# Kernel optimization log

Measured on AMD Instinct MI355X. Metric: run time of the kernel, lower is better.

## Reference

```python
"""Hybrid diffusion / flow-matching backbone: DEPTH post-norm (DeepNorm) layers over an un-noised
context prefix plus a flattened latent grid, with adaLN shift/scale/gate conditioning.

Even layers: one combined input projection feeding two parallel head groups,
  A = centred short gated convolution (4 channel groups, 256 ch) and
  B = bidirectional RWKV-7 time mixing (12 heads x 64),
  concatenated into one output projection.
Odd layers: one combined input projection feeding
  C = differential attention with 2-D axial rotary on latent tokens (6 heads, q/k 2x64, v 128) and
  D = chunked spatial-gating MLP (4 groups x 64 ch, 128-position chunks),
  concatenated into one output projection.
Every layer: expert-choice routed SwiGLU mixture (16 experts, capacity 2n/16 per routed set).

Inputs:  x (BATCH, SEQ, D_MODEL), c (BATCH, D_MODEL), ctx (BATCH, CTX_LEN, D_MODEL), c_ctx (D_MODEL,), parameters.
Output:  latent stream (BATCH, SEQ, D_MODEL).
"""
import math
import jax, jax.numpy as jnp
from jax import lax

D_MODEL = 1024
BATCH = 4
SEQ = 8192
DEPTH = 4

GRID_W = 64
CTX_LEN = 256
N_EVEN = (DEPTH + 1) // 2
N_ODD = DEPTH // 2

D_CONV = 256
CONV_WIDTH = 3
RWKV_HEADS = 12
RWKV_HD = 64
D_RWKV = RWKV_HEADS * RWKV_HD
LORA_DECAY = 64
LORA_A = 64
LORA_G = 128
RWKV_COLS = 3 * D_RWKV + 2 * LORA_DECAY + 2 * LORA_A + LORA_G
D_IN_EVEN = 3 * D_CONV + RWKV_COLS
DECAY_SCALE = math.exp(-0.5)
GN_EPS = 64e-5
DIFF_HEADS = 6
DIFF_HD = 64
DIFF_VD = 2 * DIFF_HD
D_DIFF = DIFF_HEADS * DIFF_VD
AXIS_DIM = DIFF_HD // 2
ROPE_BASE = 10000.0
Q_BLOCK = 128
GMLP_GROUPS = 4
D_GMLP = 256
GMLP_GD = D_GMLP // GMLP_GROUPS
GMLP_CHUNK = 128
D_IN_ODD = 3 * D_DIFF + 2 * D_GMLP
N_EXPERTS = 16
EC_FACTOR = 2
D_EXPERT = 2048
ALPHA = (2.0 * DEPTH) ** 0.25
BETA = (8.0 * DEPTH) ** -0.25
LN_EPS = 1e-5
RMS_EPS = 1e-5


def layer_norm(x, g, b, eps=LN_EPS):
    xf = x.astype(jnp.float32)
    mu = jnp.mean(xf, axis=-1, keepdims=True)
    var = jnp.mean(jnp.square(xf - mu), axis=-1, keepdims=True)
    return ((xf - mu) * lax.rsqrt(var + eps)).astype(x.dtype) * g + b


def rms_norm(x, g):
    xf = x.astype(jnp.float32)
    return (xf * lax.rsqrt(jnp.mean(jnp.square(xf), axis=-1, keepdims=True) + RMS_EPS)).astype(x.dtype) * g


def shift_prev(u):
    return jnp.pad(u, ((0, 0), (1, 0), (0, 0)))[:, :-1]


def shift_next(u):
    return jnp.pad(u, ((0, 0), (0, 1), (0, 0)))[:, 1:]


def short_conv_mixer(p, conv_w):
    """p (B,T,3*D_CONV) -> (B,T,D_CONV): Bg * conv3(Cg * xin), centred depthwise width-3 conv."""
    bg, cg, xin = jnp.split(p, 3, axis=-1)
    u = cg * xin
    return bg * (conv_w[0] * shift_prev(u) + conv_w[1] * u + conv_w[2] * shift_next(u))


def rwkv_features(p, shift_mu, decay_up, decay_0, a_up, a_0, g_up, k_xi, k_alpha):
    """p (B,T,RWKV_COLS) -> r,kk,v (B,T,H,K); w,a,k_rep (B,T,2,H,K) per direction; g (B,T,D_RWKV)."""
    B, T, _ = p.shape
    H, K = RWKV_HEADS, RWKV_HD
    p = p + shift_mu * (0.5 * (shift_prev(p) + shift_next(p)) - p)
    r, k, v, dd, da, dg = jnp.split(
        p, [D_RWKV, 2 * D_RWKV, 3 * D_RWKV, 3 * D_RWKV + 2 * LORA_DECAY,
            3 * D_RWKV + 2 * LORA_DECAY + 2 * LORA_A], axis=-1)
    dd = dd.reshape(B, T, 2, LORA_DECAY)
    da = da.reshape(B, T, 2, LORA_A)
    w = jnp.exp(-DECAY_SCALE * jax.nn.sigmoid(decay_0 + jnp.einsum("btdr,drc->btdc", jnp.tanh(dd), decay_up)))
    a = jax.nn.sigmoid(a_0 + jnp.einsum("btdr,drc->btdc", da, a_up))
    g = jax.nn.sigmoid(dg) @ g_up
    kk = (k * k_xi).reshape(B, T, H, K)
    kk = kk * lax.rsqrt(jnp.sum(jnp.square(kk.astype(jnp.float32)), axis=-1, keepdims=True) + 1e-12).astype(kk.dtype)
    w = w.reshape(B, T, 2, H, K)
    a = a.reshape(B, T, 2, H, K)
    k_rep = k.reshape(B, T, 1, H, K) * (1.0 + (a - 1.0) * k_alpha.reshape(H, K))
    return (r.reshape(B, T, H, K), w, kk, a, k_rep, v.reshape(B, T, H, K), g)


def wkv_scan(s0, feats, d, reverse):
    """Generalised delta-rule scan of direction d. s0 (B,H,V,K) float32 -> (final state, y (B,T,H,V))."""
    r, w, kk, a, k_rep, v, _ = feats

    def step(s, inp):
        r_t, w_t, kk_t, a_t, k_t, v_t = inp
        sa = jnp.einsum("bhvk,bhk->bhv", s, kk_t)
        s = (s * w_t[:, :, None, :] - sa[..., None] * (kk_t * a_t)[:, :, None, :]
             + v_t[..., None] * k_t[:, :, None, :])
        return s, jnp.einsum("bhvk,bhk->bhv", s, r_t)

    xs = tuple(jnp.swapaxes(z, 0, 1).astype(jnp.float32)
               for z in (r, w[:, :, d], kk, a[:, :, d], k_rep[:, :, d], v))
    s_final, ys = lax.scan(step, s0, xs, reverse=reverse)
    return s_final, jnp.swapaxes(ys, 0, 1)


def rwkv_output(y, feats, r_bonus, gn_g, gn_b):
    r, _, _, _, k_rep, v, g = feats
    B, T = r.shape[:2]
    H, K = RWKV_HEADS, RWKV_HD
    yn = layer_norm(y.astype(r.dtype), gn_g.reshape(H, K), gn_b.reshape(H, K), eps=GN_EPS)
    bonus = jnp.sum(r * jnp.mean(k_rep, axis=2) * r_bonus.reshape(H, K), axis=-1, keepdims=True) * v
    return g * (yn + bonus).reshape(B, T, D_RWKV)


def rwkv_mixer(pc, px, shift_mu, decay_up, decay_0, a_up, a_0, g_up, k_xi, k_alpha,
               r_bonus, gn_g, gn_b, ctx_out):
    fc = rwkv_features(pc, shift_mu, decay_up, decay_0, a_up, a_0, g_up, k_xi, k_alpha)
    fx = rwkv_features(px, shift_mu, decay_up, decay_0, a_up, a_0, g_up, k_xi, k_alpha)
    B = px.shape[0]
    y_c, y_x = [], []
    for d, rev in ((0, False), (1, True)):
        s0 = jnp.zeros((B, RWKV_HEADS, RWKV_HD, RWKV_HD), jnp.float32)
        s_ctx, yc_d = wkv_scan(s0, fc, d, rev)
        _, yx_d = wkv_scan(s_ctx, fx, d, rev)
        y_c.append(yc_d)
        y_x.append(yx_d)
    out_x = rwkv_output(y_x[0] + y_x[1], fx, r_bonus, gn_g, gn_b)
    out_c = rwkv_output(y_c[0] + y_c[1], fc, r_bonus, gn_g, gn_b) if ctx_out else None
    return out_c, out_x


def even_mixer(hc, hx, w_in, w_out, conv_w, shift_mu, decay_up, decay_0, a_up, a_0, g_up,
               k_xi, k_alpha, r_bonus, gn_g, gn_b, ctx_out):
    px = hx @ w_in
    pc = hc @ (w_in if ctx_out else w_in[:, 3 * D_CONV:])
    rw_c_in = pc[..., 3 * D_CONV:] if ctx_out else pc
    rw_c, rw_x = rwkv_mixer(rw_c_in, px[..., 3 * D_CONV:], shift_mu, decay_up, decay_0, a_up, a_0,
                            g_up, k_xi, k_alpha, r_bonus, gn_g, gn_b, ctx_out)
    yx = jnp.concatenate([short_conv_mixer(px[..., :3 * D_CONV], conv_w), rw_x], axis=-1) @ w_out
    yc = None
    if ctx_out:
        yc = jnp.concatenate([short_conv_mixer(pc[..., :3 * D_CONV], conv_w), rw_c], axis=-1) @ w_out
    return yc, yx


def axial_rope_tables(T):
    rows = T // GRID_W
    row = jnp.repeat(jnp.arange(rows), GRID_W).astype(jnp.float32)
    col = jnp.tile(jnp.arange(GRID_W), rows).astype(jnp.float32)
    inv = ROPE_BASE ** (-jnp.arange(0, AXIS_DIM, 2, dtype=jnp.float32) / AXIS_DIM)
    ang_r = row[:, None] * inv
    ang_c = col[:, None] * inv
    return jnp.cos(ang_r), jnp.sin(ang_r), jnp.cos(ang_c), jnp.sin(ang_c)


def rotate(x, cos, sin):
    x1, x2 = jnp.split(x, 2, axis=-1)
    cos = cos[None, :, None, None, :].astype(x.dtype)
    sin = sin[None, :, None, None, :].astype(x.dtype)
    return jnp.concatenate([x1 * cos - x2 * sin, x1 * sin + x2 * cos], axis=-1)


def axial_rope(x, tables):
    cr, sr, cc, sc = tables
    return jnp.concatenate([rotate(x[..., :AXIS_DIM], cr, sr), rotate(x[..., AXIS_DIM:], cc, sc)], axis=-1)


def diff_attn(q, k, v, lam):
    """q (B,H,2,Q,dh), k (B,H,2,L,dh), v (B,H,L,2dh) -> (B,H,Q,2dh)."""
    s = jnp.einsum("bhmqd,bhmkd->bhmqk", q, k).astype(jnp.float32) * (DIFF_HD ** -0.5)
    p = jax.nn.softmax(s, axis=-1)
    pd = (p[:, :, 0] - lam * p[:, :, 1]).astype(v.dtype)
    return jnp.einsum("bhqk,bhkv->bhqv", pd, v)


def diff_attention_mixer(qc, kc, vc, qx, kx, vx, lam_q1, lam_k1, lam_q2, lam_k2, subln_g, lam_init):
    B, T, _ = qx.shape
    tables = axial_rope_tables(T)

    def split_qk(z):
        return z.reshape(B, z.shape[1], DIFF_HEADS, 2, DIFF_HD)

    def to_bhm(z):
        return jnp.transpose(z, (0, 2, 3, 1, 4))

    def v_heads(z):
        return jnp.transpose(z.reshape(B, z.shape[1], DIFF_HEADS, DIFF_VD), (0, 2, 1, 3))

    def head_norm(o):
        return (rms_norm(o, subln_g) * (1.0 - lam_init)).reshape(B, o.shape[1], D_DIFF)

    lam = (jnp.exp(jnp.sum(lam_q1 * lam_k1).astype(jnp.float32))
           - jnp.exp(jnp.sum(lam_q2 * lam_k2).astype(jnp.float32)) + lam_init)
    kc_h, vc_h = to_bhm(split_qk(kc)), v_heads(vc)
    qx_h = to_bhm(axial_rope(split_qk(qx), tables))
    k_all = jnp.concatenate([kc_h, to_bhm(axial_rope(split_qk(kx), tables))], axis=3)
    v_all = jnp.concatenate([vc_h, v_heads(vx)], axis=2)
    nb = T // Q_BLOCK
    q_blocks = jnp.moveaxis(qx_h.reshape(B, DIFF_HEADS, 2, nb, Q_BLOCK, DIFF_HD), 3, 0)
    o_blocks = lax.map(lambda qb: diff_attn(qb, k_all, v_all, lam), q_blocks)
    out_x = head_norm(jnp.transpose(o_blocks, (1, 0, 3, 2, 4)).reshape(B, T, DIFF_HEADS, DIFF_VD))
    out_c = None
    if qc is not None:
        o_c = diff_attn(to_bhm(split_qk(qc)), kc_h, vc_h, lam)
        out_c = head_norm(jnp.transpose(o_c, (0, 2, 1, 3)))
    return out_c, out_x


def chunk_gmlp(p, ln_g, ln_b, ws, bs):
    """p (B,T,2*D_GMLP) -> (B,T,D_GMLP): u * (W_s v + b) within 128-position chunks, per channel group."""
    B, T, _ = p.shape
    u, v = jnp.split(jax.nn.gelu(p, approximate=False), 2, axis=-1)
    v = layer_norm(v, ln_g, ln_b).reshape(B, T // GMLP_CHUNK, GMLP_CHUNK, GMLP_GROUPS, GMLP_GD)
    mixed = jnp.einsum("gpq,bnqgc->bnpgc", ws, v) + jnp.transpose(bs)[None, None, :, :, None]
    return u * mixed.reshape(B, T, D_GMLP)


def odd_mixer(hc, hx, w_in, w_out, lam_q1, lam_k1, lam_q2, lam_k2, subln_g,
              gmlp_ln_g, gmlp_ln_b, gmlp_ws, gmlp_bs, lam_init, ctx_out):
    px = hx @ w_in
    qx, kx, vx, gx = jnp.split(px, [D_DIFF, 2 * D_DIFF, 3 * D_DIFF], axis=-1)
    if ctx_out:
        qc, kc, vc, gc = jnp.split(hc @ w_in, [D_DIFF, 2 * D_DIFF, 3 * D_DIFF], axis=-1)
    else:
        kc, vc = jnp.split(hc @ w_in[:, D_DIFF:3 * D_DIFF], 2, axis=-1)
        qc, gc = None, None
    att_c, att_x = diff_attention_mixer(qc, kc, vc, qx, kx, vx, lam_q1, lam_k1, lam_q2, lam_k2,
                                        subln_g, lam_init)
    yx = jnp.concatenate([att_x, chunk_gmlp(gx, gmlp_ln_g, gmlp_ln_b, gmlp_ws, gmlp_bs)], axis=-1) @ w_out
    yc = None
    if ctx_out:
        yc = jnp.concatenate([att_c, chunk_gmlp(gc, gmlp_ln_g, gmlp_ln_b, gmlp_ws, gmlp_bs)], axis=-1) @ w_out
    return yc, yx


def expert_choice_ffn(h, w_router, w_e1, w_e3, w_e2):
    """h (B,T,D): each sample's set of T tokens is routed on its own; expert e picks top-C tokens."""
    B, T, _ = h.shape
    cap = EC_FACTOR * T // N_EXPERTS
    aff = jax.nn.softmax(jnp.einsum("btd,de->bte", h, w_router).astype(jnp.float32), axis=-1)
    gate, idx = lax.top_k(jnp.swapaxes(aff, 1, 2), cap)
    b_idx = jnp.arange(B)[:, None, None]
    xs = h[b_idx, idx]
    hid = jax.nn.silu(jnp.einsum("becd,edf->becf", xs, w_e1)) * jnp.einsum("becd,edf->becf", xs, w_e3)
    ye = jnp.einsum("becf,efd->becd", hid, w_e2) * gate[..., None].astype(h.dtype)
    return jnp.zeros_like(h).at[b_idx, idx].add(ye)


def setup_inputs(seed: int = 0) -> dict:
    key = jax.random.key(seed)
    D = D_MODEL
    specs = [
        ("x", (BATCH, SEQ, D), "n", 0.0, 1.0),
        ("c", (BATCH, D), "n", 0.0, 1.0),
        ("ctx", (BATCH, CTX_LEN, D), "n", 0.0, 1.0),
        ("c_ctx", (D,), "n", 0.0, 1.0),
        ("w_mod", (DEPTH, D, 6 * D), "n", 0.0, 0.5 * D ** -0.5),
        ("b_mod", (DEPTH, 6 * D), "n", 0.0, 0.02),
        ("ln_g", (DEPTH, 2, D), "n", 1.0, 0.02),
        ("ln_b", (DEPTH, 2, D), "n", 0.0, 0.02),
        ("even_w_in", (N_EVEN, D, D_IN_EVEN), "n", 0.0, D ** -0.5),
        ("even_w_out", (N_EVEN, D_CONV + D_RWKV, D), "n", 0.0, BETA * (D_CONV + D_RWKV) ** -0.5),
        ("conv_w", (N_EVEN, CONV_WIDTH, D_CONV), "n", 0.0, CONV_WIDTH ** -0.5),
        ("shift_mu", (N_EVEN, RWKV_COLS), "u", 0.0, 1.0),
        ("decay_up", (N_EVEN, 2, LORA_DECAY, D_RWKV), "n", 0.0, 0.1 * LORA_DECAY ** -0.5),
        ("decay_0", (N_EVEN, 2, D_RWKV), "n", 0.0, 1.0),
        ("a_up", (N_EVEN, 2, LORA_A, D_RWKV), "n", 0.0, 0.5 * LORA_A ** -0.5),
        ("a_0", (N_EVEN, 2, D_RWKV), "n", 0.0, 1.0),
        ("g_up", (N_EVEN, LORA_G, D_RWKV), "n", 0.0, LORA_G ** -0.5),
        ("k_xi", (N_EVEN, D_RWKV), "n", 0.85, 0.05),
        ("k_alpha", (N_EVEN, D_RWKV), "n", 1.0, 0.05),
        ("r_bonus", (N_EVEN, D_RWKV), "n", 0.0, 0.1),
        ("gn_g", (N_EVEN, D_RWKV), "n", 1.0, 0.02),
        ("gn_b", (N_EVEN, D_RWKV), "n", 0.0, 0.02),
        ("odd_w_in", (N_ODD, D, D_IN_ODD), "n", 0.0, D ** -0.5),
        ("odd_w_out", (N_ODD, D_DIFF + D_GMLP, D), "n", 0.0, BETA * (D_DIFF + D_GMLP) ** -0.5),
        ("lam_q1", (N_ODD, DIFF_HD), "n", 0.0, 0.1),
        ("lam_k1", (N_ODD, DIFF_HD), "n", 0.0, 0.1),
        ("lam_q2", (N_ODD, DIFF_HD), "n", 0.0, 0.1),
        ("lam_k2", (N_ODD, DIFF_HD), "n", 0.0, 0.1),
        ("subln_g", (N_ODD, DIFF_VD), "n", 1.0, 0.02),
        ("gmlp_ln_g", (N_ODD, D_GMLP), "n", 1.0, 0.02),
        ("gmlp_ln_b", (N_ODD, D_GMLP), "n", 0.0, 0.02),
        ("gmlp_ws", (N_ODD, GMLP_GROUPS, GMLP_CHUNK, GMLP_CHUNK), "n", 0.0, 0.5 * GMLP_CHUNK ** -0.5),
        ("gmlp_bs", (N_ODD, GMLP_GROUPS, GMLP_CHUNK), "n", 1.0, 0.1),
        ("w_router", (DEPTH, D, N_EXPERTS), "n", 0.0, D ** -0.5),
        ("w_e1", (DEPTH, N_EXPERTS, D, D_EXPERT), "n", 0.0, D ** -0.5),
        ("w_e3", (DEPTH, N_EXPERTS, D, D_EXPERT), "n", 0.0, D ** -0.5),
        ("w_e2", (DEPTH, N_EXPERTS, D_EXPERT, D), "n", 0.0, BETA * D_EXPERT ** -0.5),
    ]
    keys = jax.random.split(key, len(specs))
    out = {}
    for i, (name, shape, kind, centre, scale) in enumerate(specs):
        if kind == "u":
            sample = jax.random.uniform(keys[i], shape, jnp.float32)
        else:
            sample = jax.random.normal(keys[i], shape, jnp.float32)
        out[name] = centre + scale * sample
    return out


def reference(x, c, ctx, c_ctx, w_mod, b_mod, ln_g, ln_b, even_w_in, even_w_out, conv_w, shift_mu,
              decay_up, decay_0, a_up, a_0, g_up, k_xi, k_alpha, r_bonus, gn_g, gn_b,
              odd_w_in, odd_w_out, lam_q1, lam_k1, lam_q2, lam_k2, subln_g, gmlp_ln_g, gmlp_ln_b,
              gmlp_ws, gmlp_bs, w_router, w_e1, w_e3, w_e2):
    for l in range(DEPTH):
        ctx_out = l < DEPTH - 1
        i = l // 2
        mod_x = jax.nn.silu(c) @ w_mod[l] + b_mod[l]
        mod_c = jax.nn.silu(c_ctx) @ w_mod[l] + b_mod[l]
        sh_m, sc_m, g_m, sh_f, sc_f, g_f = jnp.split(mod_x[:, None, :], 6, axis=-1)
        csh_m, csc_m, cg_m, csh_f, csc_f, cg_f = jnp.split(mod_c, 6)
        hx = x * (1.0 + sc_m) + sh_m
        hc = ctx * (1.0 + csc_m) + csh_m
        if l % 2 == 0:
            yc, yx = even_mixer(hc, hx, even_w_in[i], even_w_out[i], conv_w[i], shift_mu[i],
                                decay_up[i], decay_0[i], a_up[i], a_0[i], g_up[i], k_xi[i],
                                k_alpha[i], r_bonus[i], gn_g[i], gn_b[i], ctx_out)
        else:
            lam_init = 0.8 - 0.6 * math.exp(-0.3 * l)
            yc, yx = odd_mixer(hc, hx, odd_w_in[i], odd_w_out[i], lam_q1[i], lam_k1[i], lam_q2[i],
                               lam_k2[i], subln_g[i], gmlp_ln_g[i], gmlp_ln_b[i], gmlp_ws[i],
                               gmlp_bs[i], lam_init, ctx_out)
        x = layer_norm(ALPHA * x + g_m * yx, ln_g[l, 0], ln_b[l, 0])
        x = layer_norm(ALPHA * x + g_f * expert_choice_ffn(x * (1.0 + sc_f) + sh_f, w_router[l],
                                                           w_e1[l], w_e3[l], w_e2[l]),
                       ln_g[l, 1], ln_b[l, 1])
        if ctx_out:
            ctx = layer_norm(ALPHA * ctx + cg_m * yc, ln_g[l, 0], ln_b[l, 0])
            ctx = layer_norm(ALPHA * ctx + cg_f * expert_choice_ffn(ctx * (1.0 + csc_f) + csh_f, w_router[l],
                                                                    w_e1[l], w_e3[l], w_e2[l]),
                             ln_g[l, 1], ln_b[l, 1])
    return x
```

## Files before the change

kernel.hip:

```cpp
#include <hip/hip_runtime.h>
#include <cstdio>
#include <cstdint>
#include <cmath>

#ifndef MK_MULTI
#define MK_MULTI 0
#endif
#ifndef CHUNKED_SCAN
#define CHUNKED_SCAN 1
#endif

#define GAS __attribute__((address_space(1)))
#define LAS __attribute__((address_space(3)))
typedef unsigned short bf16_t;
typedef short bf16x8 __attribute__((ext_vector_type(8)));
typedef float f32x4 __attribute__((ext_vector_type(4)));
typedef float f32x2 __attribute__((ext_vector_type(2)));
typedef float f32x16 __attribute__((ext_vector_type(16)));
typedef unsigned u32x4 __attribute__((ext_vector_type(4)));
typedef unsigned u32x2 __attribute__((ext_vector_type(2)));
typedef __bf16 bf16x2_t __attribute__((ext_vector_type(2)));

constexpr int NB = 4, TT = 8192, DM = 1024, NLAT = NB * TT, CTXL = 256, NCTX = NB * CTXL, MROWS = NLAT + NCTX;
constexpr int DEPTH = 4;
constexpr int D_CONV = 256, RW_H = 12, RW_K = 64, D_RWKV = 768, RWKV_COLS = 2688, D_IN_EVEN = 3456, D_IN_EVEN_PAD = 3584;
constexpr int D_DIFF = 768, D_GMLP = 256, D_IN_ODD = 2816;
constexpr int NEXP = 16, D_EXP = 2048, CAP_L = 1024, CAP_C = 32, ESLOTS = 4352;
constexpr int P_LD = 3584;
constexpr int LORA_K = 384, LORA_N = 3840;
constexpr int LKEYS = CTXL + TT;
constexpr float ALPHA_DN = 1.6817928305074290f;
constexpr float DECAY_SCALE = 0.6065306597126334f;
constexpr float GN_EPS = 64e-5f, LN_EPS = 1e-5f, RMS_EPS = 1e-5f;
constexpr float QSCALE = 0.125f * 1.4426950408889634f;

constexpr size_t al256(size_t x) { return (x + 255) & ~(size_t)255; }
constexpr size_t WS_CTL = 0;
constexpr size_t CTL_BYTES = 65536;
constexpr size_t WS_MOD = WS_CTL + CTL_BYTES;
constexpr size_t WS_ROPE = WS_MOD + al256((size_t)DEPTH * 5 * 6144 * 4);
constexpr size_t WS_WIN = WS_ROPE + 32768;
constexpr size_t WS_WOUT = WS_WIN + (size_t)D_IN_EVEN_PAD * DM * 2;
constexpr size_t WS_WLORA = WS_WOUT + (size_t)DM * DM * 2;
constexpr size_t WS_WE13 = WS_WLORA + (size_t)LORA_N * LORA_K * 2;
constexpr size_t WE13_BYTES = (size_t)NEXP * 4096 * DM * 2, WE2_BYTES = (size_t)NEXP * DM * D_EXP * 2;
constexpr size_t WS_WE2 = WS_WE13 + 2 * WE13_BYTES;
constexpr size_t WS_X = WS_WE2 + 2 * WE2_BYTES;
constexpr size_t WS_H = WS_X + (size_t)MROWS * DM * 4;
constexpr size_t WS_A2 = WS_H + (size_t)MROWS * DM * 2;
constexpr size_t WS_P = WS_A2 + (size_t)MROWS * DM * 2;
constexpr size_t WS_AFF = WS_P + (size_t)MROWS * P_LD * 2;
constexpr size_t WS_SLOT = WS_AFF + (size_t)MROWS * 16 * 4;
constexpr size_t WS_IDX = WS_SLOT + (size_t)MROWS * 16 * 4;
constexpr size_t WS_GATE = WS_IDX + al256((size_t)NEXP * ESLOTS * 4);
constexpr size_t WS_R2 = WS_GATE + al256((size_t)NEXP * ESLOTS * 4);
constexpr int SC_REC = 1408, SC_ROW = 12 * SC_REC, SC_W = 0, SC_R = 512, SC_KK = 640, SC_V = 768, SC_B = 896, SC_KR = 1024;
constexpr size_t WS_SCN = WS_R2;
constexpr size_t WS_G = WS_SCN + (size_t)MROWS * SC_ROW;
constexpr size_t WS_LIN = WS_G + (size_t)MROWS * 768 * 2;
constexpr int CS_L = 64, CS_NCH = LKEYS / CS_L, CS_UNITS = NB * RW_H * 2;
constexpr size_t WS_CHK = WS_LIN + (size_t)MROWS * 384 * 2;
constexpr size_t WS_EVEN_END = WS_CHK + (size_t)CS_UNITS * CS_NCH * 32768;
constexpr size_t WS_Y = WS_P;
constexpr size_t WS_Q = WS_R2;
constexpr size_t WS_KA = WS_Q + (size_t)MROWS * 768 * 2;
constexpr size_t WS_VT = WS_KA + (size_t)NB * LKEYS * 768 * 2;
constexpr size_t WS_HID = WS_R2;
constexpr size_t WS_YE = WS_HID + (size_t)NEXP * ESLOTS * D_EXP * 2;
constexpr size_t WS_END = WS_EVEN_END;
static_assert(WS_END <= (size_t)2147483648ull, "workspace over 2 GiB");
static_assert((size_t)2 * MROWS * 768 * 4 <= (size_t)MROWS * P_LD * 2, "Y aliases P");
static_assert(WS_YE + (size_t)NEXP * ESLOTS * DM * 2 <= WS_END, "moe region");

constexpr int LDS_BYTES = 147456;
constexpr int LDS_MISC = 140 * 1024;
constexpr int LDS_PTAB = LDS_MISC + 256;
constexpr int NWAVES = 8, NTHR = 512;

__device__ __forceinline__ unsigned f2bf(float f) { unsigned u = __float_as_uint(f); return (u + 0x7fffu + ((u >> 16) & 1u)) >> 16; }
__device__ __forceinline__ unsigned pk2(float lo, float hi) { f32x2 v = {lo, hi}; bf16x2_t b = __builtin_convertvector(v, bf16x2_t); return __builtin_bit_cast(unsigned, b); }
__device__ __forceinline__ float bflo(unsigned u) { return __uint_as_float(u << 16); }
__device__ __forceinline__ float bfhi(unsigned u) { return __uint_as_float(u & 0xffff0000u); }
__device__ __forceinline__ float bf2f(bf16_t b) { return __uint_as_float((unsigned)b << 16); }
__device__ __forceinline__ float sigmoidf_(float x) { return 1.f / (1.f + __expf(-x)); }
__device__ __forceinline__ float wave_sum(float v) {
#pragma unroll
    for (int o = 1; o < 64; o <<= 1) v += __shfl_xor(v, o);
    return v;
}
__device__ __forceinline__ float sum16(float v) {
#pragma unroll
    for (int o = 1; o < 16; o <<= 1) v += __shfl_xor(v, o);
    return v;
}
__device__ __forceinline__ f32x4 ld4bf_(const void* p) { const u32x2 u = *(const u32x2*)p; return (f32x4){bflo(u.x), bfhi(u.x), bflo(u.y), bfhi(u.y)}; }
__device__ __forceinline__ void st4bf_(void* p, f32x4 v) { u32x2 o; o.x = pk2(v[0], v[1]); o.y = pk2(v[2], v[3]); *(u32x2*)p = o; }
__device__ __forceinline__ float max3f(float a, float b, float c) { float r; asm("v_max3_f32 %0, %1, %2, %3" : "=v"(r) : "v"(a), "v"(b), "v"(c)); return r; }
__device__ __forceinline__ int crow(int r, int hi) { return (r & 3) + 8 * (r >> 2) + 4 * hi; }
__device__ __forceinline__ float gelu_erf(float x) { return 0.5f * x * (1.f + erff(x * 0.70710678118654752f)); }

#define XB_TMO      128
#define XB_XCNT(j)  (256  + 64 * (j))
#define XB_XSUB(j)  (1280 + 64 * (j))
#define XB_XGEN(j)  (2304 + 64 * (j))
#define XB_TOP      3328
#define XB_TOPGEN   3392
#define XCD_BAR_WORDS 3456
#define XB_SPIN_CAP (1u << 20)

__device__ __forceinline__ unsigned xb_ld(unsigned* p)              { return __hip_atomic_load(p, __ATOMIC_RELAXED, __HIP_MEMORY_SCOPE_AGENT); }
__device__ __forceinline__ unsigned xb_add(unsigned* p, unsigned v) { return __hip_atomic_fetch_add(p, v, __ATOMIC_RELAXED, __HIP_MEMORY_SCOPE_AGENT); }
__device__ __forceinline__ unsigned xb_xcc_id() { return (unsigned)__builtin_amdgcn_s_getreg((3 << 11) | 20) & 0xFu; }
#define XB_SPIN(cond, bar) do { unsigned _sp = 0; while (cond) { __builtin_amdgcn_s_sleep(1); \
    if ((++_sp & 255u) == 0u) { if (xb_ld(&(bar)[XB_TMO])) break; if (_sp > XB_SPIN_CAP) { atomicAdd(&(bar)[XB_TMO], 1u); break; } } } } while (0)

struct XcdBarrier { unsigned* bar; unsigned x; volatile LAS unsigned* st; };

__device__ __forceinline__ XcdBarrier xcd_barrier_post(unsigned* bar, volatile LAS unsigned* st) {
    XcdBarrier b; b.bar = bar; b.x = xb_xcc_id(); b.st = st;
    if (threadIdx.x == 0) (void)xb_add(&bar[XB_XCNT(b.x)], 1u);
    return b;
}
__device__ __forceinline__ void xcd_barrier_complete(unsigned* bar, unsigned x, unsigned& nloc, unsigned& nx) {
    const unsigned G = gridDim.x * gridDim.y * gridDim.z;
    unsigned sum, cnt, mine, sp = 0u;
    for (;;) {
        sum = 0u; cnt = 0u; mine = 0u;
#pragma unroll
        for (unsigned j = 0; j < 16; ++j) { const unsigned c = xb_ld(&bar[XB_XCNT(j)]); sum += c; cnt += (c > 0u) ? 1u : 0u; mine = (j == x) ? c : mine; }
        if (sum == G) break;
        __builtin_amdgcn_s_sleep(1);
        if ((++sp & 255u) == 0u) { if (xb_ld(&bar[XB_TMO])) break; if (sp > XB_SPIN_CAP) { atomicAdd(&bar[XB_TMO], 1u); break; } }
    }
    nloc = mine > 0u ? mine : 1u; nx = cnt > 0u ? cnt : 1u;
}
__device__ __forceinline__ void xcd_barrier(const XcdBarrier& b) {
    asm volatile("s_waitcnt vmcnt(0)" ::: "memory");
    __syncthreads();
    if (threadIdx.x == 0) {
        unsigned* bar = b.bar;
        __builtin_amdgcn_s_waitcnt(0);
        unsigned nloc = b.st[0], nx = b.st[1];
        if (nloc == 0u) { xcd_barrier_complete(bar, b.x, nloc, nx); b.st[0] = nloc; b.st[1] = nx; }
        const unsigned old = xb_add(&bar[XB_XSUB(b.x)], 1u);
        const unsigned gen = old / nloc;
        if (old + 1u == (gen + 1u) * nloc) {
            __builtin_amdgcn_fence(__ATOMIC_RELEASE, "agent");
            asm volatile("s_waitcnt vmcnt(0)" ::: "memory");
            const unsigned og = xb_add(&bar[XB_TOP], 1u);
            const unsigned tg = og / nx;
            if (og + 1u == (tg + 1u) * nx) xb_add(&bar[XB_TOPGEN], 1u);
            else XB_SPIN(xb_ld(&bar[XB_TOPGEN]) == tg, bar);
            __builtin_amdgcn_fence(__ATOMIC_ACQUIRE, "agent");
            xb_add(&bar[XB_XGEN(b.x)], 1u);
            asm volatile("s_waitcnt vmcnt(0)" ::: "memory");
        } else {
            XB_SPIN(xb_ld(&bar[XB_XGEN(b.x)]) == gen, bar);
            __builtin_amdgcn_fence(__ATOMIC_ACQUIRE, "agent");
            asm volatile("s_waitcnt vmcnt(0)" ::: "memory");
        }
    }
    __syncthreads();
}

namespace pg8 {
constexpr int BM = 256, BK = 64, HALF = 128, HTB = HALF * BK * 2, STAGE_BYTES = 8 * HTB, NXCD = 8, WGM = 8;
__host__ __device__ __forceinline__ int lds_byte(int r, int c) { const int st = (r >> 4) * 2 + (c >> 5), rr = r & 15, cc = c & 31, ob = rr * 64 + cc * 2; return st * 1024 + (ob ^ (((ob >> 9) & 1) << 5)); }
__host__ __device__ __forceinline__ void stage_rc(int b, int& R, int& C) { const int st = b / 1024, sb = b % 1024, swz = sb ^ (((sb >> 9) & 1) << 5); R = (st >> 1) * 16 + swz / 64; C = (st & 1) * 32 + (swz % 64) / 2; }

struct Unit { int pm, pn, hf; };
struct Gemm { const bf16_t* A; const bf16_t* Bt; int K; };

template <int MODE> struct Order {
    static constexpr bool GATHER = (MODE == 1);
    int nM, nN, nwg, G, c; const int* idx; long bstride;
    __device__ __forceinline__ void init(int nM_, int nN_, int G_, int c_, const int* idx_, long bstride_) { nM = nM_; nN = nN_; nwg = nM * nN; G = G_; c = c_; idx = idx_; bstride = bstride_; }
    __device__ __forceinline__ bool next(int i, Unit& u) const {
        const long L = (long)i * G + c; if (L >= nwg) return false;
        int wgid = (int)L; { const int q = nwg / NXCD, r = nwg % NXCD, xcd = wgid % NXCD, off = wgid / NXCD; wgid = (xcd < r ? xcd * (q + 1) : r * (q + 1) + (xcd - r) * q) + off; }
        const int nig = WGM * nN, gid = wgid / nig, fm = gid * WGM, gsz = (nM - fm) < WGM ? (nM - fm) : WGM;
        u.pm = fm + ((wgid % nig) % gsz); u.pn = (wgid % nig) / gsz; u.hf = (MODE != 0 && (u.pm % 17) == 16) ? 1 : 0; return true;
    }
    __device__ __forceinline__ unsigned arow(const Unit& u, int r) const { if (MODE == 1) return (unsigned)idx[u.pm * BM + r]; return (unsigned)(u.pm * BM + r); }
    __device__ __forceinline__ long bbase(const Unit& u, int K) const { long o = (long)u.pn * BM * K; if (MODE != 0) o += (long)(u.pm / 17) * bstride; return o; }
};

template <int MODE> struct OrderExp {
    static constexpr bool GATHER = (MODE == 1);
    int nN, G, c0; const int* idx; long bstride;
    __device__ __forceinline__ void init(int nN_, int G_, int c_, const int* idx_, long bstride_) { nN = nN_; G = G_; c0 = c_; idx = idx_; bstride = bstride_; }
    __device__ __forceinline__ bool next(int i0, Unit& u) const {
        const int v = i0 * G + c0, i = v >> 8, c = v & 255;
        const int x = c & 7, slot = c >> 3, per = 32 / nN, nfull = 256 / (8 * per);
        if (i > nfull) return false;
        if (i < nfull) { u.pn = slot / per; const int f = (i * 8 + x) * per + (slot % per); u.pm = (f >> 4) * 17 + (f & 15); u.hf = 0; return true; }
        if (i == nfull && slot < 2 * nN) { u.pn = slot >> 1; u.pm = (x * 2 + (slot & 1)) * 17 + 16; u.hf = 1; return true; }
        return false;
    }
    __device__ __forceinline__ unsigned arow(const Unit& u, int r) const { if (MODE == 1) return (unsigned)idx[u.pm * BM + r]; return (unsigned)(u.pm * BM + r); }
    __device__ __forceinline__ long bbase(const Unit& u, int K) const { return (long)u.pn * BM * K + (long)(u.pm / 17) * bstride; }
};

template <class Epi, class Sched>
__device__ __forceinline__ void gemm_phase(LAS unsigned char* lds, const Gemm g, const Sched& S, const Epi& E) {
    int tid = threadIdx.x; asm volatile("" : "+v"(tid));
    const int wid = __builtin_amdgcn_readfirstlane(tid >> 6), wr = wid >> 2, wc = wid & 3;
    const int K = g.K, nt = K / BK;
    unsigned voffB[2];
    { const int lane = tid & 63, fr = lane & 15, fq = lane >> 4; (void)fr; (void)fq; }
#pragma unroll
    for (int i = 0; i < 2; ++i) { int R, Cc; stage_rc(tid * 16 + i * 8192, R, Cc); voffB[i] = (unsigned)(R * K + Cc) * 2u; }
    const size_t kstep = (size_t)(BK * 2);
    const size_t hstep = (size_t)HALF * K * 2;
    const unsigned ldsw = (unsigned)wid * 1024u;
    const int aoff = lds_byte(wr * 64 + (tid & 15), ((tid & 63) >> 4) * 8), boff = lds_byte(wc * 32 + (tid & 15), ((tid & 63) >> 4) * 8);
#define PG8_SA(b, h) (((b) * 2 + (h)) * HTB)
#define PG8_SB(b, h) ((4 + (b) * 2 + (h)) * HTB)
#define PG8_STAGE(bufoff, gbase, voff) do { _Pragma("unroll") for (int _i = 0; _i < 2; ++_i) \
        __builtin_amdgcn_global_load_lds((const unsigned*)((const char*)(gbase) + (voff)[_i]), (LAS unsigned*)(lds + (bufoff) + ldsw + _i * 8192), 16, 0, 0); } while (0)
#define PG8_LDA(dst, b, h) do { _Pragma("unroll") for (int m = 0; m < 4; ++m) _Pragma("unroll") for (int k = 0; k < 2; ++k) dst[m][k] = *(const LAS bf16x8*)(lds + PG8_SA(b, h) + aoff + m * 2048 + k * 1024); } while (0)
#define PG8_LDB(dst, b, h) do { _Pragma("unroll") for (int n = 0; n < 2; ++n) _Pragma("unroll") for (int k = 0; k < 2; ++k) dst[n][k] = *(const LAS bf16x8*)(lds + PG8_SB(b, h) + boff + n * 2048 + k * 1024); } while (0)
#define PG8_MMA(ai, bj, At, Bt) do { __builtin_amdgcn_s_setprio(1); _Pragma("unroll") for (int m = 0; m < 4; ++m) _Pragma("unroll") for (int n = 0; n < 2; ++n) _Pragma("unroll") for (int k = 0; k < 2; ++k) \
        acc[ai][bj][m][n] = __builtin_amdgcn_mfma_f32_16x16x32_bf16(Bt[n][k], At[m][k], acc[ai][bj][m][n], 0, 0, 0); __builtin_amdgcn_s_setprio(0); } while (0)
#define PG8_WAIT_V(n) asm volatile("s_waitcnt vmcnt(" #n ")" ::: "memory")
#define PG8_WAIT_L(n) asm volatile("s_waitcnt lgkmcnt(" #n ")" ::: "memory")
#define PG8_BAR __builtin_amdgcn_s_barrier()
#define PG8_SCHED __builtin_amdgcn_sched_barrier(0)
#define PG8_ROWOFFS(dst, u, tq) do { _Pragma("unroll") for (int _i = 0; _i < 2; ++_i) { int _R, _C; stage_rc((tq) * 16 + _i * 8192, _R, _C); _Pragma("unroll") for (int _h = 0; _h < 2; ++_h) dst[_h][_i] = (S.arow(u, _h * HALF + _R) * (unsigned)K + (unsigned)_C) * 2u; } } while (0)
    Unit cur, nxt; int ui = 0;
    if (!S.next(0, cur)) return;
    float zf = 0.f; asm volatile("" : "+v"(zf));
    f32x4 acc[2][2][4][2];
#pragma unroll
    for (int a = 0; a < 2; ++a)
#pragma unroll
        for (int b = 0; b < 2; ++b)
#pragma unroll
            for (int m = 0; m < 4; ++m)
#pragma unroll
                for (int n = 0; n < 2; ++n) acc[a][b][m][n] = (f32x4){zf, zf, zf, zf};
    bf16x8 At[4][2], B0[2][2], B1[2][2];
    unsigned vcur[2][2];
    if constexpr (Sched::GATHER) { PG8_ROWOFFS(vcur, cur, tid); }
    const char* const Ab = (const char*)g.A;
    const char* cA = Sched::GATHER ? Ab : Ab + (size_t)(unsigned)__builtin_amdgcn_readfirstlane((int)S.arow(cur, 0)) * K * 2;
#define PG8_STAGEA(bufoff, ptr, h) do { if constexpr (Sched::GATHER) { PG8_STAGE(bufoff, ptr, vcur[h]); } else { PG8_STAGE(bufoff, (ptr) + (h) * hstep, voffB); } } while (0)
    const char* cB = (const char*)g.Bt + (size_t)S.bbase(cur, K) * 2;
    PG8_STAGE(PG8_SB(0, 0), cB, voffB); PG8_STAGE(PG8_SB(0, 1), cB + hstep, voffB); PG8_STAGEA(PG8_SA(0, 0), cA, 0); PG8_STAGEA(PG8_SA(0, 1), cA, 1);
    if (wr == 1) PG8_BAR;
    PG8_WAIT_V(2); PG8_BAR;
    PG8_STAGE(PG8_SB(1, 0), cB + kstep, voffB); PG8_STAGEA(PG8_SA(1, 0), cA + kstep, 0); PG8_STAGE(PG8_SB(1, 1), cB + hstep + kstep, voffB);
    PG8_WAIT_V(6); PG8_BAR;
    for (;;) {
        const bool has_next = S.next(ui + 1, nxt);
        const char* nB = has_next ? (const char*)g.Bt + (size_t)S.bbase(nxt, K) * 2 : cB;
        const char* nA = (Sched::GATHER || !has_next) ? cA : Ab + (size_t)(unsigned)__builtin_amdgcn_readfirstlane((int)S.arow(nxt, 0)) * K * 2;
#pragma unroll 1
        for (int t = 0; t < nt; t += 2) {
            const bool last = (t == nt - 2);
            const char* a1 = cA + (size_t)(t + 1) * kstep;
            const char* a2 = last ? nA : cA + (size_t)(t + 2) * kstep; const char* b2 = last ? nB : cB + (size_t)(t + 2) * kstep;
            const char* a3 = a2 + kstep; const char* b3 = b2 + kstep;
            PG8_LDB(B0, 0, 0); PG8_LDB(B1, 0, 1); PG8_SCHED; PG8_LDA(At, 0, 0); PG8_STAGEA(PG8_SA(1, 1), a1, 1);
            PG8_WAIT_V(8); PG8_WAIT_L(0); PG8_BAR; PG8_MMA(0, 0, At, B0); PG8_MMA(0, 1, At, B1); PG8_BAR; PG8_SCHED;
            if constexpr (Sched::GATHER) { if (last && has_next) { int tq = tid; asm volatile("" : "+v"(tq)); PG8_ROWOFFS(vcur, nxt, tq); } }
            PG8_LDA(At, 0, 1); PG8_STAGE(PG8_SB(0, 0), b2, voffB); PG8_STAGE(PG8_SB(0, 1), b2 + hstep, voffB); PG8_STAGEA(PG8_SA(0, 0), a2, 0);
            PG8_WAIT_V(8); PG8_WAIT_L(0); PG8_BAR; if (!cur.hf) { PG8_MMA(1, 0, At, B0); PG8_MMA(1, 1, At, B1); } PG8_BAR; PG8_SCHED;
            PG8_LDB(B0, 1, 0); PG8_LDB(B1, 1, 1); PG8_SCHED; PG8_LDA(At, 1, 0); PG8_STAGEA(PG8_SA(0, 1), a2, 1);
            PG8_WAIT_V(8); PG8_WAIT_L(0); PG8_BAR; PG8_MMA(0, 0, At, B0); PG8_MMA(0, 1, At, B1); PG8_BAR; PG8_SCHED;
            PG8_LDA(At, 1, 1); PG8_STAGE(PG8_SB(1, 0), b3, voffB); PG8_STAGE(PG8_SB(1, 1), b3 + hstep, voffB); PG8_STAGEA(PG8_SA(1, 0), a3, 0);
            PG8_WAIT_V(8); PG8_WAIT_L(0); PG8_BAR; if (!cur.hf) { PG8_MMA(1, 0, At, B0); PG8_MMA(1, 1, At, B1); } PG8_BAR; PG8_SCHED;
        }
        if (wr == 0) PG8_BAR;
        { int tz = tid; asm volatile("" : "+v"(tz)); const int ln = tz & 63; E(acc, cur, wr, wc, ln & 15, ln >> 4); }
        if (!has_next) break;
#pragma unroll
        for (int a = 0; a < 2; ++a)
#pragma unroll
            for (int b = 0; b < 2; ++b)
#pragma unroll
                for (int m = 0; m < 4; ++m)
#pragma unroll
                    for (int n = 0; n < 2; ++n) acc[a][b][m][n] = (f32x4){zf, zf, zf, zf};
        cur = nxt; cB = nB; cA = nA; ++ui;
        if (wr == 1) PG8_BAR;
    }
    PG8_WAIT_V(0);
    PG8_BAR;
#undef PG8_SA
#undef PG8_SB
#undef PG8_STAGE
#undef PG8_LDA
#undef PG8_LDB
#undef PG8_MMA
#undef PG8_WAIT_V
#undef PG8_WAIT_L
#undef PG8_BAR
#undef PG8_SCHED
#undef PG8_ROWOFFS
#undef PG8_STAGEA
}

#define EPI_LOOP for (int ai = 0; ai < 2; ++ai) for (int m = 0; m < 4; ++m) for (int bj = 0; bj < 2; ++bj) for (int n = 0; n < 2; ++n)
struct EpiBf16 {
    bf16_t* O; int ldc;
    __device__ __forceinline__ void operator()(const f32x4 (&acc)[2][2][4][2], const Unit& u, int wr, int wc, int fr, int fq) const {
        const int row0 = u.pm * BM + wr * 64 + fr, col0 = u.pn * BM + wc * 32 + 4 * fq;
#pragma unroll
        for (int ai = 0; ai < 2; ++ai)
#pragma unroll
            for (int m = 0; m < 4; ++m) { bf16_t* rowp = O + (size_t)(row0 + ai * HALF + m * 16) * ldc + col0;
#pragma unroll
                for (int bj = 0; bj < 2; ++bj)
#pragma unroll
                    for (int n = 0; n < 2; ++n) { const f32x4 v = acc[ai][bj][m][n]; u32x2 o; o.x = pk2(v[0], v[1]); o.y = pk2(v[2], v[3]); *(u32x2*)(rowp + bj * HALF + n * 16) = o; } }
    }
};
struct EpiOdd {
    bf16_t* P; bf16_t* Q; bf16_t* KA; const float* rope;
    __device__ __forceinline__ void operator()(const f32x4 (&acc)[2][2][4][2], const Unit& u, int wr, int wc, int fr, int fq) const {
        const int row0 = u.pm * BM + wr * 64 + fr, col0 = u.pn * BM + wc * 32 + 4 * fq;
        if (u.pn >= 6) {
#pragma unroll
            for (int ai = 0; ai < 2; ++ai)
#pragma unroll
                for (int m = 0; m < 4; ++m) { bf16_t* rowp = P + (size_t)(row0 + ai * HALF + m * 16) * P_LD + col0;
#pragma unroll
                    for (int bj = 0; bj < 2; ++bj)
#pragma unroll
                        for (int n = 0; n < 2; ++n) { const f32x4 v = acc[ai][bj][m][n]; u32x2 o; o.x = pk2(v[0], v[1]); o.y = pk2(v[2], v[3]); *(u32x2*)(rowp + bj * HALF + n * 16) = o; } }
            return;
        }
        const bool isk = u.pn >= 3, isctx = u.pm >= NLAT / BM; const int axis = wc & 1;
        const int cq = col0 - (isk ? 768 : 0);
        f32x4 csr[2][4], snr[2][4];
#pragma unroll
        for (int ai = 0; ai < 2; ++ai)
#pragma unroll
            for (int m = 0; m < 4; ++m) { const int row = row0 + ai * HALF + m * 16; csr[ai][m] = (f32x4){1.f, 1.f, 1.f, 1.f}; snr[ai][m] = (f32x4){0.f, 0.f, 0.f, 0.f};
                if (!isctx) { const int t = row & (TT - 1); const int pos = axis ? 128 + (t & 63) : (t >> 6);
                    csr[ai][m] = *(const f32x4*)(rope + pos * 16 + 4 * fq); snr[ai][m] = *(const f32x4*)(rope + 192 * 16 + pos * 16 + 4 * fq); } }
#pragma unroll
        for (int ai = 0; ai < 2; ++ai)
#pragma unroll
            for (int m = 0; m < 4; ++m) { const int row = row0 + ai * HALF + m * 16;
                const f32x4 cs = csr[ai][m], sn = snr[ai][m]; size_t orow;
                if (!isctx) { const int t = row & (TT - 1); orow = isk ? (size_t)(row >> 13) * LKEYS + CTXL + t : (size_t)row; }
                else { const int rc = row - NLAT; orow = isk ? (size_t)(rc >> 8) * LKEYS + (rc & 255) : (size_t)row; }
                bf16_t* op = (isk ? KA : Q) + orow * 768 + cq; const float sc = isk ? 1.f : QSCALE;
#pragma unroll
                for (int bj = 0; bj < 2; ++bj) { const f32x4 x1 = acc[ai][bj][m][0], x2 = acc[ai][bj][m][1];
                    const f32x4 o1 = (x1 * cs - x2 * sn) * sc, o2 = (x1 * sn + x2 * cs) * sc;
                    u32x2 a; a.x = pk2(o1[0], o1[1]); a.y = pk2(o1[2], o1[3]); *(u32x2*)(op + bj * HALF) = a;
                    u32x2 b; b.x = pk2(o2[0], o2[1]); b.y = pk2(o2[2], o2[3]); *(u32x2*)(op + bj * HALF + 16) = b; } }
    }
};
struct EpiRes {
    float* X; const float* modl;
    __device__ __forceinline__ void operator()(const f32x4 (&acc)[2][2][4][2], const Unit& u, int wr, int wc, int fr, int fq) const {
        const int row0 = u.pm * BM + wr * 64 + fr, col0 = u.pn * BM + wc * 32 + 4 * fq;
        const int mi = (u.pm * BM < NLAT) ? (u.pm * BM) / TT : 4;
        const float* gate = modl + mi * 6144 + 2 * DM;
        f32x4 gv[2][2];
#pragma unroll
        for (int bj = 0; bj < 2; ++bj)
#pragma unroll
            for (int n = 0; n < 2; ++n) gv[bj][n] = *(const f32x4*)(gate + col0 + bj * HALF + n * 16);
#pragma unroll
        for (int ai = 0; ai < 2; ++ai) { f32x4 xr[4][2][2];
#pragma unroll
            for (int m = 0; m < 4; ++m) { const float* rowp = X + (size_t)(row0 + ai * HALF + m * 16) * DM + col0;
#pragma unroll
                for (int bj = 0; bj < 2; ++bj)
#pragma unroll
                    for (int n = 0; n < 2; ++n) xr[m][bj][n] = *(const f32x4*)(rowp + bj * HALF + n * 16); }
#pragma unroll
            for (int m = 0; m < 4; ++m) { float* rowp = X + (size_t)(row0 + ai * HALF + m * 16) * DM + col0;
#pragma unroll
                for (int bj = 0; bj < 2; ++bj)
#pragma unroll
                    for (int n = 0; n < 2; ++n) *(f32x4*)(rowp + bj * HALF + n * 16) = xr[m][bj][n] * ALPHA_DN + gv[bj][n] * acc[ai][bj][m][n]; } }
    }
};
struct EpiSwiGLU {
    bf16_t* HID;
    __device__ __forceinline__ void operator()(const f32x4 (&acc)[2][2][4][2], const Unit& u, int wr, int wc, int fr, int fq) const {
        const int row0 = u.pm * BM + wr * 64 + fr, f0 = u.pn * HALF + wc * 32 + 4 * fq;
#pragma unroll
        for (int ai = 0; ai < 2; ++ai) if (ai == 0 || !u.hf)
#pragma unroll
            for (int m = 0; m < 4; ++m) { bf16_t* rowp = HID + (size_t)(row0 + ai * HALF + m * 16) * D_EXP + f0;
#pragma unroll
                for (int n = 0; n < 2; ++n) { const f32x4 a = acc[ai][0][m][n], b = acc[ai][1][m][n]; float h[4];
#pragma unroll
                    for (int j = 0; j < 4; ++j) h[j] = a[j] / (1.f + __expf(-a[j])) * b[j];
                    u32x2 o; o.x = pk2(h[0], h[1]); o.y = pk2(h[2], h[3]); *(u32x2*)(rowp + n * 16) = o; } }
    }
};
struct EpiYE {
    bf16_t* YE; const float* gate;
    __device__ __forceinline__ void operator()(const f32x4 (&acc)[2][2][4][2], const Unit& u, int wr, int wc, int fr, int fq) const {
        const int row0 = u.pm * BM + wr * 64 + fr, col0 = u.pn * BM + wc * 32 + 4 * fq;
        float gts[2][4];
#pragma unroll
        for (int ai = 0; ai < 2; ++ai)
#pragma unroll
            for (int m = 0; m < 4; ++m) gts[ai][m] = gate[row0 + ai * HALF + m * 16];
#pragma unroll
        for (int ai = 0; ai < 2; ++ai) if (ai == 0 || !u.hf)
#pragma unroll
            for (int m = 0; m < 4; ++m) { const int row = row0 + ai * HALF + m * 16; const float gt = gts[ai][m]; bf16_t* rowp = YE + (size_t)row * DM + col0;
#pragma unroll
                for (int bj = 0; bj < 2; ++bj)
#pragma unroll
                    for (int n = 0; n < 2; ++n) { const f32x4 v = acc[ai][bj][m][n] * gt; u32x2 o; o.x = pk2(v[0], v[1]); o.y = pk2(v[2], v[3]); *(u32x2*)(rowp + bj * HALF + n * 16) = o; } }
    }
};
struct EpiLora {
    unsigned char* SCN; bf16_t* G; const float* decay0; const float* a0; const float* kalpha;
    __device__ __forceinline__ void operator()(const f32x4 (&acc)[2][2][4][2], const Unit& u, int wr, int wc, int fr, int fq) const {
        const int row0 = u.pm * BM + wr * 64 + fr;
        const int seg = u.pn / 3, cb = (u.pn % 3) * BM + wc * 32 + 4 * fq;
#pragma unroll
        for (int bj = 0; bj < 2; ++bj)
#pragma unroll
            for (int n = 0; n < 2; ++n) {
                const int col = cb + bj * HALF + n * 16, head = col >> 6, kx = col & 63;
                if (seg < 2) {
                    const f32x4 d0 = *(const f32x4*)(decay0 + seg * 768 + col);
#pragma unroll
                    for (int ai = 0; ai < 2; ++ai)
#pragma unroll
                        for (int m = 0; m < 4; ++m) { const int row = row0 + ai * HALF + m * 16; f32x4 w;
#pragma unroll
                            for (int j = 0; j < 4; ++j) { const float lw = -DECAY_SCALE * sigmoidf_(d0[j] + acc[ai][bj][m][n][j]); w[j] = CHUNKED_SCAN ? lw : __expf(lw); }
                            *(f32x4*)(SCN + (size_t)(row * 12 + head) * SC_REC + SC_W + seg * 256 + kx * 4) = w; __builtin_amdgcn_sched_barrier(0); }
                } else if (seg < 4) {
                    const int d = seg - 2;
                    const f32x4 a00 = *(const f32x4*)(a0 + d * 768 + col), kal = *(const f32x4*)(kalpha + col);
                    u32x2 kkr[2][4], ksr[2][4];
#pragma unroll
                    for (int ai = 0; ai < 2; ++ai)
#pragma unroll
                        for (int m = 0; m < 4; ++m) { const unsigned char* base = SCN + (size_t)((row0 + ai * HALF + m * 16) * 12 + head) * SC_REC + kx * 2;
                            kkr[ai][m] = *(const u32x2*)(base + SC_KK); ksr[ai][m] = *(const u32x2*)(base + SC_KR + 256 * d); }
#pragma unroll
                    for (int ai = 0; ai < 2; ++ai)
#pragma unroll
                        for (int m = 0; m < 4; ++m) { const int row = row0 + ai * HALF + m * 16; unsigned char* base = SCN + (size_t)(row * 12 + head) * SC_REC + kx * 2;
                            const f32x4 kk = {bflo(kkr[ai][m].x), bfhi(kkr[ai][m].x), bflo(kkr[ai][m].y), bfhi(kkr[ai][m].y)}; const f32x4 ks = {bflo(ksr[ai][m].x), bfhi(ksr[ai][m].x), bflo(ksr[ai][m].y), bfhi(ksr[ai][m].y)}; f32x4 bb, kr;
#pragma unroll
                            for (int j = 0; j < 4; ++j) { const float a = sigmoidf_(a00[j] + acc[ai][bj][m][n][j]); bb[j] = kk[j] * a; kr[j] = ks[j] * (1.f + (a - 1.f) * kal[j]); }
                            st4bf_(base + SC_B + 256 * d, bb); st4bf_(base + SC_KR + 256 * d, kr); __builtin_amdgcn_sched_barrier(0); }
                } else {
#pragma unroll
                    for (int ai = 0; ai < 2; ++ai)
#pragma unroll
                        for (int m = 0; m < 4; ++m) { const int row = row0 + ai * HALF + m * 16; const f32x4 v = acc[ai][bj][m][n]; u32x2 o; o.x = pk2(v[0], v[1]); o.y = pk2(v[2], v[3]);
                            *(u32x2*)(G + (size_t)row * 768 + col) = o; }
                }
            }
    }
};
}

struct Args { const float* in[37]; float* out; unsigned char* ws; int lo, hi; };
enum { I_X = 0, I_C, I_CTX, I_CCTX, I_WMOD, I_BMOD, I_LNG, I_LNB, I_EWIN, I_EWOUT, I_CONVW, I_MU, I_DUP, I_D0, I_AUP, I_A0, I_GUP, I_KXI, I_KAL, I_RBON, I_GNG, I_GNB,
       I_OWIN, I_OWOUT, I_LQ1, I_LK1, I_LQ2, I_LK2, I_SUBG, I_GLNG, I_GLNB, I_GWS, I_GBS, I_WR, I_WE1, I_WE3, I_WE2 };

struct Ctx {
    LAS unsigned char* lds;
    int tid, lane, wave, G, vcu, gw, NGW;
};
__device__ __forceinline__ void mkctx(Ctx& C, LAS unsigned char* lds) {
    int tid = threadIdx.x; asm volatile("" : "+v"(tid));
    C.lds = lds; C.tid = tid; C.lane = tid & 63; C.wave = __builtin_amdgcn_readfirstlane(tid >> 6);
    C.G = gridDim.x; { const int bx = blockIdx.x; C.vcu = (C.G % 8 == 0) ? (bx % 8) * (C.G / 8) + bx / 8 : bx; }
    C.gw = blockIdx.x * NWAVES + C.wave; C.NGW = C.G * NWAVES;
}
#define GLOBAL_PTR(T, v) ((T*)(__attribute__((address_space(1))) T*)(v))
__device__ __forceinline__ void ldargs(Args& A, LAS unsigned char* lds) {
    LAS const u32x2* tb = (LAS const u32x2*)(lds + LDS_PTAB); asm volatile("" : "+v"(tb));
#pragma unroll
    for (int i = 0; i < 37; ++i) { const u32x2 v = tb[i]; A.in[i] = GLOBAL_PTR(const float, ((unsigned long long)(unsigned)__builtin_amdgcn_readfirstlane((int)v.y) << 32) | (unsigned)__builtin_amdgcn_readfirstlane((int)v.x)); }
    { const u32x2 v = tb[37]; A.out = GLOBAL_PTR(float, ((unsigned long long)(unsigned)__builtin_amdgcn_readfirstlane((int)v.y) << 32) | (unsigned)__builtin_amdgcn_readfirstlane((int)v.x)); }
    { const u32x2 v = tb[38]; A.ws = GLOBAL_PTR(unsigned char, ((unsigned long long)(unsigned)__builtin_amdgcn_readfirstlane((int)v.y) << 32) | (unsigned)__builtin_amdgcn_readfirstlane((int)v.x)); }
    A.lo = 0; A.hi = 0;
}
__device__ __forceinline__ int row_mi(int row) { return row < NLAT ? (row >> 13) : 4; }

__device__ __forceinline__ void phase_init(const Ctx& C, const Args& A) {
    unsigned char* ws = A.ws;
    float* MOD = (float*)(ws + WS_MOD);
    LAS float* sv = (LAS float*)C.lds;
    LAS float* red = sv + 5 * 1024;
    for (int i = C.tid; i < 5 * 1024; i += NTHR) { const int v = i >> 10, k = i & 1023; const float c = (v < 4) ? A.in[I_C][v * DM + k] : A.in[I_CCTX][k]; sv[i] = c / (1.f + __expf(-c)); }
    __syncthreads();
    const int j = C.tid & 127, kp = C.tid >> 7;
    for (int it = blockIdx.x; it < DEPTH * 48; it += C.G) {
        const int l = it / 48, cg = it % 48, col = cg * 128 + j;
        const float* W = A.in[I_WMOD] + (size_t)l * DM * 6144 + col;
        float a0 = 0.f, a1 = 0.f, a2 = 0.f, a3 = 0.f, a4 = 0.f;
#pragma unroll 4
        for (int k = kp * 256; k < kp * 256 + 256; ++k) { const float w = W[(size_t)k * 6144]; a0 += sv[k] * w; a1 += sv[1024 + k] * w; a2 += sv[2048 + k] * w; a3 += sv[3072 + k] * w; a4 += sv[4096 + k] * w; }
        red[(kp * 5 + 0) * 128 + j] = a0; red[(kp * 5 + 1) * 128 + j] = a1; red[(kp * 5 + 2) * 128 + j] = a2; red[(kp * 5 + 3) * 128 + j] = a3; red[(kp * 5 + 4) * 128 + j] = a4;
        __syncthreads();
        for (int o = C.tid; o < 5 * 128; o += NTHR) { const int v = o >> 7, jj = o & 127; const int cc = cg * 128 + jj;
            const float s = red[(0 * 5 + v) * 128 + jj] + red[(1 * 5 + v) * 128 + jj] + red[(2 * 5 + v) * 128 + jj] + red[(3 * 5 + v) * 128 + jj];
            MOD[((size_t)l * 5 + v) * 6144 + cc] = s + A.in[I_BMOD][l * 6144 + cc]; }
        __syncthreads();
    }
    if (blockIdx.x == C.G - 1) { float* rope = (float*)(ws + WS_ROPE);
        for (int i = C.tid; i < 192 * 16; i += NTHR) { const int pos = i >> 4, j = i & 15; const float ang = (float)(pos < 128 ? pos : pos - 128) * powf(10000.f, -(float)j * (1.f / 16.f));
            rope[i] = cosf(ang); rope[192 * 16 + i] = sinf(ang); } }
    f32x4* X4 = (f32x4*)(ws + WS_X);
    const f32x4* x4 = (const f32x4*)A.in[I_X]; const f32x4* c4 = (const f32x4*)A.in[I_CTX];
    const size_t nl = (size_t)NLAT * DM / 4, nc = (size_t)NCTX * DM / 4;
    for (size_t i = (size_t)blockIdx.x * NTHR + C.tid; i < nl + nc; i += (size_t)C.G * NTHR) X4[i] = (i < nl) ? x4[i] : c4[i - nl];
}

__device__ __forceinline__ void transpose_item(const float* W, int ldw, int k0, int n0, bf16_t* WT, int ldt, int drow0, LAS float* scr, int lane) {
    { float v[64]; const float* src = W + (size_t)k0 * ldw + n0 + lane;
#pragma unroll
      for (int k = 0; k < 64; ++k) v[k] = __builtin_nontemporal_load(src + (size_t)k * ldw);
#pragma unroll
      for (int k = 0; k < 64; ++k) scr[k * 65 + lane] = v[k]; }
    asm volatile("s_waitcnt lgkmcnt(0)" ::: "memory");
    const int c = lane & 7;
#pragma unroll
    for (int j = 0; j < 8; ++j) { const int n = (lane >> 3) + 8 * j; const LAS float* s = scr + (8 * c) * 65 + n;
        u32x4 o; o.x = pk2(s[0 * 65], s[1 * 65]); o.y = pk2(s[2 * 65], s[3 * 65]); o.z = pk2(s[4 * 65], s[5 * 65]); o.w = pk2(s[6 * 65], s[7 * 65]);
        *(u32x4*)(WT + (size_t)(drow0 + n) * ldt + k0 + 8 * c) = o; }
    asm volatile("s_waitcnt lgkmcnt(0)" ::: "memory");
}
__device__ __forceinline__ void conv_items(const Ctx& C, const Args& A, int l, int gw, int NGW, bool do_in, bool do_out, bool do_exp) {
    unsigned char* ws = A.ws;
    const int i2 = l >> 1; const bool odd = (l & 1);
    LAS float* scr = (LAS float*)C.lds + C.wave * (64 * 65);
    bf16_t* WIN = (bf16_t*)(ws + WS_WIN); bf16_t* WOUT = (bf16_t*)(ws + WS_WOUT); bf16_t* WE13 = (bf16_t*)(ws + WS_WE13 + (size_t)(l & 1) * WE13_BYTES); bf16_t* WE2 = (bf16_t*)(ws + WS_WE2 + (size_t)(l & 1) * WE2_BYTES);
    const int nin = odd ? D_IN_ODD : D_IN_EVEN;
    const float* win = odd ? A.in[I_OWIN] + (size_t)i2 * DM * D_IN_ODD : A.in[I_EWIN] + (size_t)i2 * DM * D_IN_EVEN;
    const float* wout = odd ? A.in[I_OWOUT] + (size_t)i2 * DM * DM : A.in[I_EWOUT] + (size_t)i2 * DM * DM;
    const int n_in = do_in ? 16 * (nin / 64) : 0, n_out = do_out ? 16 * 16 : 0, n_e13 = do_exp ? NEXP * 2 * 16 * 32 : 0, n_e2 = do_exp ? NEXP * 32 * 16 : 0;
    const int total = n_in + n_out + n_e13 + n_e2;
    for (int it = gw; it < total; it += NGW) {
        int r = it;
        if (r < n_in) { const int nb = nin / 64, kb = r / nb, nn = r % nb; transpose_item(win, nin, kb * 64, nn * 64, WIN, DM, nn * 64, scr, C.lane); continue; } r -= n_in;
        if (r < n_out) { const int kb = r / 16, nn = r % 16; transpose_item(wout, DM, kb * 64, nn * 64, WOUT, DM, nn * 64, scr, C.lane); continue; } r -= n_out;
        if (r < n_e13) { const int e = r / 1024, q = r % 1024, mat = q / 512, q2 = q % 512, kb = q2 / 32, nn = q2 % 32;
            const float* W = (mat ? A.in[I_WE3] : A.in[I_WE1]) + ((size_t)l * NEXP + e) * DM * D_EXP;
            const int f0 = nn * 64; const int drow = (f0 >> 7) * 256 + mat * 128 + (f0 & 127);
            transpose_item(W, D_EXP, kb * 64, f0, WE13 + (size_t)e * 4096 * DM, DM, drow, scr, C.lane); continue; } r -= n_e13;
        { const int e = r / 512, q = r % 512, kb = q / 16, nn = q % 16;
            const float* W = A.in[I_WE2] + ((size_t)l * NEXP + e) * D_EXP * DM;
            transpose_item(W, DM, kb * 64, nn * 64, WE2 + (size_t)e * DM * D_EXP, D_EXP, nn * 64, scr, C.lane); }
    }
}
__device__ __forceinline__ void phase_conv(const Ctx& C, const Args& A, int l) {
    unsigned char* ws = A.ws;
    const int i2 = l >> 1; const bool odd = (l & 1);
    bf16_t* WIN = (bf16_t*)(ws + WS_WIN);
    const bool early = CHUNKED_SCAN && odd;
    if (l > 0) conv_items(C, A, l, C.gw, C.NGW, !early, true, !early);
    if (!odd) {
        u32x4* z = (u32x4*)(WIN + (size_t)D_IN_EVEN * DM);
        unsigned zz = 0u; asm volatile("" : "+v"(zz));
        for (int i = blockIdx.x * NTHR + C.tid; i < (D_IN_EVEN_PAD - D_IN_EVEN) * DM / 8; i += C.G * NTHR) z[i] = (u32x4){zz, zz, zz, zz};
        bf16_t* WL = (bf16_t*)(ws + WS_WLORA);
        const float* dup = A.in[I_DUP] + (size_t)i2 * 2 * 64 * 768; const float* aup = A.in[I_AUP] + (size_t)i2 * 2 * 64 * 768; const float* gup = A.in[I_GUP] + (size_t)i2 * 128 * 768;
        for (int i = blockIdx.x * NTHR + C.tid; i < LORA_N * LORA_K; i += C.G * NTHR) {
            const int kk = i / LORA_N, n = i % LORA_N, seg = n / 768, col = n % 768; float v = 0.f;
            if (seg == 0) { if (kk < 64) v = dup[(size_t)(0 * 64 + kk) * 768 + col]; }
            else if (seg == 1) { if (kk >= 64 && kk < 128) v = dup[(size_t)(1 * 64 + kk - 64) * 768 + col]; }
            else if (seg == 2) { if (kk >= 128 && kk < 192) v = aup[(size_t)(0 * 64 + kk - 128) * 768 + col]; }
            else if (seg == 3) { if (kk >= 192 && kk < 256) v = aup[(size_t)(1 * 64 + kk - 192) * 768 + col]; }
            else { if (kk >= 256) v = gup[(size_t)(kk - 256) * 768 + col]; }
            WL[(size_t)n * LORA_K + kk] = (bf16_t)f2bf(v);
        }
    }
}

__device__ __forceinline__ void phase_modh(const Ctx& C, const Args& A, int l) {
    const float* X = (const float*)(A.ws + WS_X); bf16_t* H = (bf16_t*)(A.ws + WS_H); const float* MOD = (const float*)(A.ws + WS_MOD) + (size_t)l * 5 * 6144;
    for (int row = C.gw; row < MROWS; row += C.NGW) {
        const float* md = MOD + row_mi(row) * 6144;
#pragma unroll
        for (int j = 0; j < 4; ++j) { const int col = 4 * C.lane + 256 * j; const f32x4 x = *(const f32x4*)(X + (size_t)row * DM + col), sh = *(const f32x4*)(md + col), sc = *(const f32x4*)(md + DM + col);
            const f32x4 h = x * (sc + 1.f) + sh; u32x2 o; o.x = pk2(h[0], h[1]); o.y = pk2(h[2], h[3]); *(u32x2*)(H + (size_t)row * DM + col) = o; }
    }
}

__device__ __forceinline__ f32x4 ld4bf(const bf16_t* p) { const u32x2 u = *(const u32x2*)p; return (f32x4){bflo(u.x), bfhi(u.x), bflo(u.y), bfhi(u.y)}; }
__device__ __forceinline__ void st4bf(bf16_t* p, f32x4 v) { u32x2 o; o.x = pk2(v[0], v[1]); o.y = pk2(v[2], v[3]); *(u32x2*)p = o; }
__device__ __forceinline__ void seq_info(int row, bool& hasp, bool& hasn) {
    if (row < NLAT) { const int t = row & (TT - 1); hasp = t > 0; hasn = t < TT - 1; }
    else { const int t = (row - NLAT) & (CTXL - 1); hasp = t > 0; hasn = t < CTXL - 1; }
}
struct Ef1Row { u32x2 bg, ua, ub, m[11]; };
__device__ __forceinline__ f32x4 bf4(u32x2 u) { return (f32x4){bflo(u.x), bfhi(u.x), bflo(u.y), bfhi(u.y)}; }
__device__ __forceinline__ void ef1_load(Ef1Row& R, const bf16_t* P, int row, int lane) {
    row = row < 0 ? 0 : row > MROWS - 1 ? MROWS - 1 : row;
    const bf16_t* p = P + (size_t)row * P_LD + 4 * lane;
    R.bg = *(const u32x2*)p; R.ua = *(const u32x2*)(p + 256); R.ub = *(const u32x2*)(p + 512);
#pragma unroll
    for (int it = 0; it < 11; ++it) R.m[it] = *(const u32x2*)(p + 768 + it * 256);
}
__device__ __forceinline__ void phase_ef1(const Ctx& C, const Args& A, int l) {
    const int i2 = l >> 1; unsigned char* ws = A.ws;
    const bf16_t* P = (const bf16_t*)(ws + WS_P); bf16_t* A2 = (bf16_t*)(ws + WS_A2); unsigned char* SCN = ws + WS_SCN; bf16_t* LIN = (bf16_t*)(ws + WS_LIN);
    const float* cw = A.in[I_CONVW] + (size_t)i2 * 3 * 256; const float* mu = A.in[I_MU] + (size_t)i2 * RWKV_COLS; const float* kxi = A.in[I_KXI] + (size_t)i2 * 768;
    const int j4 = 4 * C.lane;
    const f32x4 w0 = *(const f32x4*)(cw + j4), w1 = *(const f32x4*)(cw + 256 + j4), w2 = *(const f32x4*)(cw + 512 + j4);
    f32x4 mur[11], kxr[3];
#pragma unroll
    for (int it = 0; it < 11; ++it) mur[it] = (it * 256 + j4 < RWKV_COLS) ? *(const f32x4*)(mu + it * 256 + j4) : (f32x4){0.f, 0.f, 0.f, 0.f};
#pragma unroll
    for (int it = 0; it < 3; ++it) kxr[it] = *(const f32x4*)(kxi + it * 256 + j4);
    const int row0 = (int)(((long)C.gw * MROWS) / C.NGW), row1 = (int)(((long)(C.gw + 1) * MROWS) / C.NGW);
    Ef1Row Ra, Rb, Rc, Rd;
    ef1_load(Ra, P, row0 - 1, C.lane); ef1_load(Rb, P, row0, C.lane); ef1_load(Rc, P, row0 + 1, C.lane);
    for (int row = row0; row < row1; ++row) {
        ef1_load(Rd, P, row + 2, C.lane);
        bool hasp, hasn; seq_info(row, hasp, hasn);
        const float fp = hasp ? 1.f : 0.f, fn = hasn ? 1.f : 0.f;
        {
            const f32x4 bg = bf4(Rb.bg), u0 = bf4(Rb.ua) * bf4(Rb.ub), um = bf4(Ra.ua) * bf4(Ra.ub) * fp, up = bf4(Rc.ua) * bf4(Rc.ub) * fn;
            st4bf(A2 + (size_t)row * DM + j4, bg * (w0 * um + w1 * u0 + w2 * up));
        }
#pragma unroll
        for (int it = 0; it < 11; ++it) {
            const int c = it * 256 + j4;
            if (c < RWKV_COLS) {
                const f32x4 x0 = bf4(Rb.m[it]), xm = bf4(Ra.m[it]) * fp, xp = bf4(Rc.m[it]) * fn, m4 = mur[it];
                const f32x4 ps = x0 + m4 * ((xm + xp) * 0.5f - x0);
                if (it < 3) { const int head = c >> 6, kx = c & 63; st4bf_(SCN + (size_t)(row * 12 + head) * SC_REC + SC_R + kx * 2, ps); }
                else if (it < 6) { const int c1 = c - 768, head = c1 >> 6, kx = c1 & 63; const f32x4 kv = ps * kxr[it < 6 ? (it >= 3 ? it - 3 : 0) : 0];
                    const float ss = sum16(kv[0] * kv[0] + kv[1] * kv[1] + kv[2] * kv[2] + kv[3] * kv[3]); const float rn = rsqrtf(ss + 1e-12f);
                    unsigned char* base = SCN + (size_t)(row * 12 + head) * SC_REC + kx * 2;
                    st4bf_(base + SC_KK, kv * rn); st4bf_(base + SC_KR, ps); st4bf_(base + SC_KR + 256, ps); }
                else if (it < 9) { const int c1 = c - 1536, head = c1 >> 6, kx = c1 & 63; st4bf_(SCN + (size_t)(row * 12 + head) * SC_REC + SC_V + kx * 2, ps); }
                else { const int c1 = c - 2304; f32x4 o;
                    if (c1 < 128) { o = (f32x4){tanhf(ps[0]), tanhf(ps[1]), tanhf(ps[2]), tanhf(ps[3])}; }
                    else if (c1 < 256) { o = ps; }
                    else { o = (f32x4){sigmoidf_(ps[0]), sigmoidf_(ps[1]), sigmoidf_(ps[2]), sigmoidf_(ps[3])}; }
                    st4bf(LIN + (size_t)row * LORA_K + c1, o); }
            }
        }
        Ra = Rb; Rb = Rc; Rc = Rd;
    }
}

__device__ __forceinline__ int scan_row(int i, int b, int d) {
    if (d == 0) return i < CTXL ? NLAT + b * CTXL + i : b * TT + (i - CTXL);
    return i < CTXL ? NLAT + b * CTXL + (CTXL - 1 - i) : b * TT + (TT - 1 - (i - CTXL));
}
__device__ __forceinline__ float red8(float v) {
    v += __uint_as_float((unsigned)__builtin_amdgcn_update_dpp(0, (int)__float_as_uint(v), 0xB1, 0xF, 0xF, true));
    v += __uint_as_float((unsigned)__builtin_amdgcn_update_dpp(0, (int)__float_as_uint(v), 0x4E, 0xF, 0xF, true));
    v += __uint_as_float((unsigned)__builtin_amdgcn_update_dpp(0, (int)__float_as_uint(v), 0x141, 0xF, 0xF, true));
    return v;
}
__device__ __forceinline__ float red16(float v) {
    v += __uint_as_float((unsigned)__builtin_amdgcn_update_dpp(0, (int)__float_as_uint(v), 0xB1, 0xF, 0xF, true));
    v += __uint_as_float((unsigned)__builtin_amdgcn_update_dpp(0, (int)__float_as_uint(v), 0x4E, 0xF, 0xF, true));
    v += __uint_as_float((unsigned)__builtin_amdgcn_update_dpp(0, (int)__float_as_uint(v), 0x141, 0xF, 0xF, true));
    v += __uint_as_float((unsigned)__builtin_amdgcn_update_dpp(0, (int)__float_as_uint(v), 0x140, 0xF, 0xF, true));
    return v;
}
__device__ __forceinline__ void phase_scan(const Ctx& C, const Args& A) {
    for (int u = blockIdx.x; u < 192; u += C.G) {
    const int half = u & 1, d = (u >> 1) & 1, h = (u >> 2) % 12, b = u / 48;
    const unsigned char* SCN = A.ws + WS_SCN; float* Y = (float*)(A.ws + WS_Y) + (size_t)d * MROWS * 768;
    LAS float* buf = (LAS float*)C.lds; LAS float* ybuf = buf + 2 * 32 * 352;
    constexpr int NCH = LKEYS / 32;
    u32x4 st[4];
    int ps_[4], psrc[4], pdst[4]; bool pf32[4];
#pragma unroll
    for (int j = 0; j < 4; ++j) { const int p = C.tid + NTHR * j; const int s = p / 52, q = p % 52; ps_[j] = s;
        if (q < 16) { psrc[j] = SC_W + 256 * d + q * 16; pdst[j] = s * 352 + q * 4; pf32[j] = true; }
        else if (q < 48) { const int vec = (q - 16) >> 3, part = (q - 16) & 7; const int so = vec == 0 ? SC_KK : vec == 1 ? SC_B + 256 * d : vec == 2 ? SC_KR + 256 * d : SC_R;
            psrc[j] = so + part * 16; pdst[j] = s * 352 + 64 * (vec + 1) + part * 8; pf32[j] = false; }
        else { const int part = q - 48; psrc[j] = SC_V + half * 64 + part * 16; pdst[j] = s * 352 + 320 + part * 8; pf32[j] = false; } }
    const int sgn = d ? -1 : 1;
    const unsigned char* SCNh = SCN + (size_t)h * SC_REC;
#define SCAN_ROW0(c) (((c) * 32 < CTXL) ? (NLAT + b * CTXL + (d ? CTXL - 1 - (c) * 32 : (c) * 32)) : (b * TT + (d ? TT - 1 - ((c) * 32 - CTXL) : (c) * 32 - CTXL)))
#define SCAN_LOADG(c) do { const int row0_ = SCAN_ROW0(c); _Pragma("unroll") for (int j = 0; j < 4; ++j) if (j < 3 || C.tid < 1664 - 3 * NTHR) { \
        st[j] = *(const u32x4*)(SCNh + (size_t)(row0_ + sgn * ps_[j]) * SC_ROW + psrc[j]); } } while (0)
#define SCAN_STORE(bi) do { _Pragma("unroll") for (int j = 0; j < 4; ++j) if (j < 3 || C.tid < 1664 - 3 * NTHR) { LAS float* dp = buf + (bi) * (32 * 352) + pdst[j]; \
        if (pf32[j]) *(LAS u32x4*)dp = st[j]; \
        else { *(LAS f32x4*)dp = (f32x4){bflo(st[j].x), bfhi(st[j].x), bflo(st[j].y), bfhi(st[j].y)}; *(LAS f32x4*)(dp + 4) = (f32x4){bflo(st[j].z), bfhi(st[j].z), bflo(st[j].w), bfhi(st[j].w)}; } } } while (0)
    SCAN_LOADG(0); SCAN_STORE(0); __syncthreads();
    f32x2 Sa = {0.f, 0.f}, Sb = {0.f, 0.f};
    const int rl = C.lane >> 4, ks = C.lane & 15;
    float ycol = 0.f;
#define SC_LD(R, s) do { const LAS float* bp_ = cur + (s) * 352 + ks * 4; \
        R##w = *(const LAS f32x4*)(bp_); R##k = *(const LAS f32x4*)(bp_ + 64); R##b = *(const LAS f32x4*)(bp_ + 128); R##q = *(const LAS f32x4*)(bp_ + 192); R##r = *(const LAS f32x4*)(bp_ + 256); \
        R##vv = cur[(s) * 352 + 320 + C.wave * 4 + rl]; } while (0)
#define SC_LO(v) ((f32x2){v[0], v[1]})
#define SC_HI(v) ((f32x2){v[2], v[3]})
#define SC_DPP(x, ctrl) __uint_as_float((unsigned)__builtin_amdgcn_update_dpp(0, (int)__float_as_uint(x), ctrl, 0xF, 0xF, true))
#define SC_STEP(R, P, s) do { \
        f32x2 pa = __builtin_elementwise_fma(Sb, SC_HI(R##k), Sa * SC_LO(R##k)), py = __builtin_elementwise_fma(Sb, SC_HI(P##r), Sa * SC_LO(P##r)); \
        float a_ = pa.x + pa.y, y_ = py.x + py.y; \
        a_ += SC_DPP(a_, 0xB1); y_ += SC_DPP(y_, 0xB1); a_ += SC_DPP(a_, 0x4E); y_ += SC_DPP(y_, 0x4E); \
        a_ += SC_DPP(a_, 0x141); y_ += SC_DPP(y_, 0x141); a_ += SC_DPP(a_, 0x140); y_ += SC_DPP(y_, 0x140); \
        ycol = (ks == ((s) & 15)) ? y_ : ycol; \
        const f32x2 na = {-a_, -a_}, vv2 = {R##vv, R##vv}; \
        Sa = __builtin_elementwise_fma(Sa, SC_LO(R##w), __builtin_elementwise_fma(na, SC_LO(R##b), vv2 * SC_LO(R##q))); \
        Sb = __builtin_elementwise_fma(Sb, SC_HI(R##w), __builtin_elementwise_fma(na, SC_HI(R##b), vv2 * SC_HI(R##q))); } while (0)
    f32x4 Aw, Ak, Ab, Aq, Ar, Bw, Bk, Bb, Bq, Br, Cw, Ck, Cb, Cq, Cr, Dw, Dk, Db, Dq, Dr; float Avv, Bvv, Cvv, Dvv;
    Dr = (f32x4){0.f, 0.f, 0.f, 0.f};
    for (int c = 0; c < NCH; ++c) {
        if (c + 1 < NCH) SCAN_LOADG(c + 1);
        {
            const LAS float* cur = buf + (c & 1) * (32 * 352);
            LAS float* yb = ybuf + (c & 1) * 1024 + C.wave * 4 + rl + ks * 32;
            SC_LD(A, 0); SC_LD(B, 1);
#pragma unroll 1
            for (int s = 0; s < 32; s += 4) {
                SC_LD(C, s + 2); __builtin_amdgcn_sched_barrier(0); SC_STEP(A, D, s); __builtin_amdgcn_sched_barrier(0);
                SC_LD(D, s + 3); __builtin_amdgcn_sched_barrier(0); SC_STEP(B, A, s + 1); __builtin_amdgcn_sched_barrier(0);
                SC_LD(A, s + 4); __builtin_amdgcn_sched_barrier(0); SC_STEP(C, B, s + 2); __builtin_amdgcn_sched_barrier(0);
                SC_LD(B, s + 5); __builtin_amdgcn_sched_barrier(0); SC_STEP(D, C, s + 3); __builtin_amdgcn_sched_barrier(0);
                if ((s & 15) == 12) yb[(s & 16) * 32] = ycol;
            }
        }
        if (c + 1 < NCH) SCAN_STORE((c + 1) & 1);
        __syncthreads();
        { const int row0_ = SCAN_ROW0(c);
#pragma unroll
          for (int i = 0; i < 2; ++i) { const int e = C.tid + NTHR * i, s = e >> 5, r = e & 31;
            const int row = (s > 0) ? row0_ + sgn * (s - 1) : scan_row(c * 32 - 1, b, d);
            if (s > 0 || c > 0) Y[(size_t)row * 768 + h * 64 + half * 32 + r] = ybuf[(c & 1) * 1024 + e]; } }
    }
    {
        f32x2 py = __builtin_elementwise_fma(Sb, SC_HI(Dr), Sa * SC_LO(Dr)); float y_ = py.x + py.y;
        y_ += SC_DPP(y_, 0xB1); y_ += SC_DPP(y_, 0x4E); y_ += SC_DPP(y_, 0x141); y_ += SC_DPP(y_, 0x140);
        if (ks == 0) Y[(size_t)scan_row(LKEYS - 1, b, d) * 768 + h * 64 + half * 32 + C.wave * 4 + rl] = y_;
    }
    __syncthreads();
    }
#undef SCAN_LOADG
#undef SCAN_STORE
#undef SCAN_ROW0
#undef SC_LD
#undef SC_STEP
#undef SC_LO
#undef SC_HI
#undef SC_DPP
}

constexpr int CSP = 72;
constexpr int CS_MAT = 64 * CSP * 2;
constexpr int CS_WT = 0, CS_KB = CS_MAT, CS_BB = 2 * CS_MAT, CS_RT = 3 * CS_MAT, CS_BHT = 4 * CS_MAT, CS_KHT = 5 * CS_MAT, CS_VMT = 6 * CS_MAT;
constexpr int CS_M2F = 7 * CS_MAT;
constexpr int CS_M1T = CS_M2F + 16384;
constexpr int CS_N2 = CS_M1T + CS_MAT;
constexpr int CS_GT = CS_N2 + CS_MAT;
constexpr int CS_Z = CS_M2F, CS_U = CS_M2F + CS_MAT;
constexpr int CS_GL = CS_GT + 2 * CS_MAT;
static_assert(CS_GL + 256 <= LDS_MISC, "chunked-scan LDS map");
template <bool SWZB = false>
__device__ __forceinline__ void cs_mma(f32x16& acc, const LAS unsigned char* Am, const LAS unsigned char* Bm, int ti, int tj, int r32, int hi) {
    const LAS unsigned char* ap = Am + (ti * 32 + r32) * (CSP * 2) + hi * 16; const int brow = tj * 32 + r32; const LAS unsigned char* bp = Bm + brow * (CSP * 2);
    const int sw = SWZB ? ((brow >> 3) & 7) : 0;
#pragma unroll
    for (int ks = 0; ks < 4; ++ks) acc = __builtin_amdgcn_mfma_f32_32x32x16_bf16(*(const LAS bf16x8*)(ap + ks * 32), *(const LAS bf16x8*)(bp + (((ks * 2 + hi) ^ sw) * 16)), acc, 0, 0, 0);
}
__device__ __forceinline__ void cs_store_t(LAS unsigned char* Om, const f32x16& acc, int ti, int tj, int r32, int hi) {
    LAS unsigned char* op = Om + (tj * 32 + r32) * (CSP * 2) + (ti * 32 + 4 * hi) * 2;
#pragma unroll
    for (int g = 0; g < 4; ++g) { u32x2 o; o.x = pk2(acc[4 * g], acc[4 * g + 1]); o.y = pk2(acc[4 * g + 2], acc[4 * g + 3]); *(LAS u32x2*)(op + g * 16) = o; }
}
#define CS_BAR() asm volatile("s_waitcnt lgkmcnt(0)\n\ts_barrier" ::: "memory")
__device__ __forceinline__ void phase_csa(const Ctx& C, const Args& A) {
    const unsigned char* SCN = A.ws + WS_SCN; unsigned char* CHK = A.ws + WS_CHK;
    LAS unsigned char* L = C.lds;
    const int r32 = C.lane & 31, hi = C.lane >> 5;
    float lwv[8]; u32x4 ukk, ub, ukr, ur, uv;
#define CSA_GEOM(cu_) const int unit = (cu_) / CS_NCH, ch = (cu_) % CS_NCH; const int d = unit & 1, h = (unit >> 1) % 12, b = unit / 24; \
        const int step0 = ch * CS_L; const int sgn = d ? -1 : 1; \
        const int row0 = (step0 < CTXL) ? (NLAT + b * CTXL + (d ? CTXL - 1 - step0 : step0)) : (b * TT + (d ? TT - 1 - (step0 - CTXL) : step0 - CTXL)); \
        const unsigned char* rec0 = SCN + (size_t)row0 * SC_ROW + (size_t)h * SC_REC;
#define CSA_LOAD(cu_) do { CSA_GEOM(cu_); \
        { const int k = C.tid & 63, sg = C.tid >> 6; _Pragma("unroll") for (int j = 0; j < 8; ++j) lwv[j] = *(const float*)(rec0 + (long)sgn * (8 * sg + j) * SC_ROW + SC_W + 256 * d + k * 4); } \
        { const int t = C.tid >> 3, k0 = (C.tid & 7) * 8; const unsigned char* rp = rec0 + (long)sgn * t * SC_ROW; \
          ukk = *(const u32x4*)(rp + SC_KK + k0 * 2); ub = *(const u32x4*)(rp + SC_B + 256 * d + k0 * 2); ukr = *(const u32x4*)(rp + SC_KR + 256 * d + k0 * 2); ur = *(const u32x4*)(rp + SC_R + k0 * 2); uv = *(const u32x4*)(rp + SC_V + k0 * 2); } } while (0)
    if ((int)blockIdx.x < CS_UNITS * CS_NCH) CSA_LOAD((int)blockIdx.x);
    for (int cu = blockIdx.x; cu < CS_UNITS * CS_NCH; cu += C.G) {
        LAS float* csf = (LAS float*)(L + CS_M2F);
        LAS float* seg = (LAS float*)(L + CS_N2);
        { const int k = C.tid & 63, sg = C.tid >> 6;
#pragma unroll
          for (int j = 1; j < 8; ++j) lwv[j] += lwv[j - 1];
          seg[sg * 64 + k] = lwv[7];
          CS_BAR();
          float off = 0.f, tot = 0.f;
#pragma unroll
          for (int s2 = 0; s2 < 8; ++s2) { const float v = seg[s2 * 64 + k]; off += (s2 < sg) ? v : 0.f; tot += v; }
#pragma unroll
          for (int j = 0; j < 8; ++j) csf[(8 * sg + j) * 65 + k] = lwv[j] + off;
          if (sg == 7) ((LAS float*)(L + CS_GL))[k] = __expf(tot); }
        CS_BAR();
        { const int t = C.tid >> 3, k0 = (C.tid & 7) * 8;
          float wt[8], kb[8], bb[8], rt[8], bh[8], kh[8];
#pragma unroll
          for (int j = 0; j < 8; ++j) { const unsigned pkk = j < 2 ? ukk.x : j < 4 ? ukk.y : j < 6 ? ukk.z : ukk.w, pb = j < 2 ? ub.x : j < 4 ? ub.y : j < 6 ? ub.z : ub.w, pkr = j < 2 ? ukr.x : j < 4 ? ukr.y : j < 6 ? ukr.z : ukr.w, pr = j < 2 ? ur.x : j < 4 ? ur.y : j < 6 ? ur.z : ur.w;
              const float kkv = (j & 1) ? bfhi(pkk) : bflo(pkk), bv = (j & 1) ? bfhi(pb) : bflo(pb), krv = (j & 1) ? bfhi(pkr) : bflo(pkr), rv = (j & 1) ? bfhi(pr) : bflo(pr);
              const float cst = csf[t * 65 + k0 + j], csp = t > 0 ? csf[(t - 1) * 65 + k0 + j] : 0.f, csl = csf[63 * 65 + k0 + j];
              const float einv = __expf(-cst), el = __expf(csl - cst);
              wt[j] = kkv * __expf(csp); kb[j] = krv * einv; bb[j] = bv * einv; rt[j] = rv * __expf(cst); bh[j] = bv * el; kh[j] = krv * el; }
          u32x4 o;
          o.x = pk2(wt[0], wt[1]); o.y = pk2(wt[2], wt[3]); o.z = pk2(wt[4], wt[5]); o.w = pk2(wt[6], wt[7]); *(LAS u32x4*)(L + CS_WT + t * (CSP * 2) + k0 * 2) = o;
          o.x = pk2(kb[0], kb[1]); o.y = pk2(kb[2], kb[3]); o.z = pk2(kb[4], kb[5]); o.w = pk2(kb[6], kb[7]); *(LAS u32x4*)(L + CS_KB + t * (CSP * 2) + k0 * 2) = o;
          o.x = pk2(bb[0], bb[1]); o.y = pk2(bb[2], bb[3]); o.z = pk2(bb[4], bb[5]); o.w = pk2(bb[6], bb[7]); *(LAS u32x4*)(L + CS_BB + t * (CSP * 2) + k0 * 2) = o;
          o.x = pk2(rt[0], rt[1]); o.y = pk2(rt[2], rt[3]); o.z = pk2(rt[4], rt[5]); o.w = pk2(rt[6], rt[7]); *(LAS u32x4*)(L + CS_RT + t * (CSP * 2) + k0 * 2) = o;
#pragma unroll
          for (int j = 0; j < 8; ++j) { const int to = ((((t >> 3) ^ ((k0 >> 3) & 7)) * 8) + (t & 7)) * 2;
              *(LAS bf16_t*)(L + CS_BHT + (k0 + j) * (CSP * 2) + to) = (bf16_t)f2bf(bh[j]); *(LAS bf16_t*)(L + CS_KHT + (k0 + j) * (CSP * 2) + to) = (bf16_t)f2bf(kh[j]);
              const unsigned pv = j < 2 ? uv.x : j < 4 ? uv.y : j < 6 ? uv.z : uv.w; *(LAS bf16_t*)(L + CS_VMT + (k0 + j) * (CSP * 2) + to) = (bf16_t)((j & 1) ? (pv >> 16) : (pv & 0xffffu)); } }
        if (cu + C.G < CS_UNITS * CS_NCH) CSA_LOAD(cu + C.G);
        CS_BAR();
        for (int job = C.wave; job < 12; job += NWAVES) { const int p = job >> 2, ti = (job >> 1) & 1, tj = job & 1;
            f32x16 acc;
#pragma unroll
            for (int i = 0; i < 16; ++i) acc[i] = 0.f;
            if (p == 0) { cs_mma(acc, L + CS_WT, L + CS_BB, ti, tj, r32, hi);
                const int i = tj * 32 + r32; LAS float* mp = (LAS float*)(L + CS_M2F) + i * 64;
#pragma unroll
                for (int reg = 0; reg < 16; ++reg) { const int t = ti * 32 + crow(reg, hi); mp[(t & 3) * 16 + (t >> 2)] = (i < t) ? acc[reg] : 0.f; } }
            else if (p == 1) { cs_mma(acc, L + CS_WT, L + CS_KB, ti, tj, r32, hi);
                const int i = tj * 32 + r32;
#pragma unroll
                for (int reg = 0; reg < 16; ++reg) { const int t = ti * 32 + crow(reg, hi); acc[reg] = (i < t) ? acc[reg] : 0.f; }
                cs_store_t(L + CS_M1T, acc, ti, tj, r32, hi); }
            else { cs_mma(acc, L + CS_BB, L + CS_RT, ti, tj, r32, hi);
                const int t = tj * 32 + r32;
#pragma unroll
                for (int reg = 0; reg < 16; ++reg) { const int i = ti * 32 + crow(reg, hi); acc[reg] = (i <= t) ? acc[reg] : 0.f; }
                cs_store_t(L + CS_N2, acc, ti, tj, r32, hi); } }
        CS_BAR();
        { const int c = C.tid >> 2, q = C.tid & 3; f32x2 acc2[8];
          { const LAS unsigned char* rcol = (c < 64) ? (L + CS_WT + c * 2) : (L + CS_M1T + (c - 64) * (CSP * 2)); const int rstride = (c < 64) ? CSP * 2 : 2;
#pragma unroll
            for (int j = 0; j < 16; ++j) acc2[j >> 1][j & 1] = bf2f(*(const LAS bf16_t*)(rcol + (4 * j + q) * rstride)); }
          const LAS float* m2c = (const LAS float*)(L + CS_M2F) + q * 16;
#pragma clang loop unroll(full)
          for (int i = 0; i < 64; ++i) {
              const float mine = -acc2[i >> 3][(i >> 2) & 1];
              float gi;
              switch (i & 3) { case 0: gi = __uint_as_float((unsigned)__builtin_amdgcn_update_dpp(0, (int)__float_as_uint(mine), 0x00, 0xF, 0xF, true)); break;
                               case 1: gi = __uint_as_float((unsigned)__builtin_amdgcn_update_dpp(0, (int)__float_as_uint(mine), 0x55, 0xF, 0xF, true)); break;
                               case 2: gi = __uint_as_float((unsigned)__builtin_amdgcn_update_dpp(0, (int)__float_as_uint(mine), 0xAA, 0xF, 0xF, true)); break;
                               default: gi = __uint_as_float((unsigned)__builtin_amdgcn_update_dpp(0, (int)__float_as_uint(mine), 0xFF, 0xF, 0xF, true)); break; }
              const f32x2 g2 = {gi, gi};
#pragma unroll
              for (int j4 = (i >> 4); j4 < 4; ++j4) { const f32x4 m = *(const LAS f32x4*)(m2c + i * 64 + j4 * 4);
#pragma unroll
                  for (int h = 0; h < 2; ++h) { const int p = 2 * j4 + h;
                      if (2 * p >= (i >> 2)) acc2[p] += (f32x2){m[2 * h], m[2 * h + 1]} * g2;
                      else if (2 * p + 1 >= (i >> 2)) acc2[p][1] += m[2 * h + 1] * gi; } }
          }
#pragma unroll
          for (int j = 0; j < 16; ++j) *(LAS bf16_t*)(L + CS_GT + c * (CSP * 2) + (4 * j + q) * 2) = (bf16_t)f2bf(-acc2[j >> 1][j & 1]); }
        CS_BAR();
        unsigned char* outp = CHK + (size_t)cu * 32768;
        for (int job = C.wave; job < 16; job += NWAVES) { const int p = job >> 2, ti = (job >> 1) & 1, tj = job & 1;
            f32x16 acc;
            if (p == 0) {
                const LAS unsigned char* rp = L + CS_RT + (tj * 32 + r32) * (CSP * 2) + (ti * 32 + 4 * hi) * 2;
#pragma unroll
                for (int g = 0; g < 4; ++g) { const u32x2 u = *(const LAS u32x2*)(rp + g * 16); acc[4 * g] = bflo(u.x); acc[4 * g + 1] = bfhi(u.x); acc[4 * g + 2] = bflo(u.y); acc[4 * g + 3] = bfhi(u.y); }
                cs_mma(acc, L + CS_GT, L + CS_N2, ti, tj, r32, hi);
#pragma unroll
                for (int g = 0; g < 4; ++g) { u32x2 o; o.x = pk2(acc[4 * g], acc[4 * g + 1]); o.y = pk2(acc[4 * g + 2], acc[4 * g + 3]);
                    *(u32x2*)(outp + 8192 + (((tj * 4 + 2 * ti + (g >> 1)) * 64 + (g & 1) * 32 + r32) * 16) + hi * 8) = o; } }
            else if (p == 1) {
#pragma unroll
                for (int i = 0; i < 16; ++i) acc[i] = 0.f;
                cs_mma(acc, L + CS_KB, L + CS_RT, ti, tj, r32, hi);
                const int t = tj * 32 + r32;
#pragma unroll
                for (int reg = 0; reg < 16; ++reg) { const int i = ti * 32 + crow(reg, hi); acc[reg] = (i <= t) ? acc[reg] : 0.f; }
                cs_mma(acc, L + CS_GT + 64 * (CSP * 2), L + CS_N2, ti, tj, r32, hi);
                cs_store_t(L + CS_Z, acc, ti, tj, r32, hi); }
            else if (p == 2) {
#pragma unroll
                for (int i = 0; i < 16; ++i) acc[i] = 0.f;
                cs_mma<true>(acc, L + CS_GT, L + CS_BHT, ti, tj, r32, hi);
                const int k = tj * 32 + r32; const float gl = ((const LAS float*)(L + CS_GL))[k];
#pragma unroll
                for (int reg = 0; reg < 16; ++reg) { const int cc = ti * 32 + crow(reg, hi); acc[reg] += (cc == k) ? gl : 0.f; }
#pragma unroll
                for (int g = 0; g < 4; ++g) { u32x2 o; o.x = pk2(acc[4 * g], acc[4 * g + 1]); o.y = pk2(acc[4 * g + 2], acc[4 * g + 3]);
                    *(u32x2*)(outp + (((tj * 4 + 2 * ti + (g >> 1)) * 64 + (g & 1) * 32 + r32) * 16) + hi * 8) = o; } }
            else {
                const int krow = tj * 32 + r32; const LAS unsigned char* kp = L + CS_KHT + krow * (CSP * 2) + hi * 8;
#pragma unroll
                for (int g = 0; g < 4; ++g) { const u32x2 u = *(const LAS u32x2*)(kp + (((ti * 4 + g) ^ ((krow >> 3) & 7)) * 16)); acc[4 * g] = bflo(u.x); acc[4 * g + 1] = bfhi(u.x); acc[4 * g + 2] = bflo(u.y); acc[4 * g + 3] = bfhi(u.y); }
                cs_mma<true>(acc, L + CS_GT + 64 * (CSP * 2), L + CS_BHT, ti, tj, r32, hi);
                cs_store_t(L + CS_U, acc, ti, tj, r32, hi); } }
        CS_BAR();
        { const int p = C.wave >> 2, ti = (C.wave >> 1) & 1, tj = C.wave & 1;
          f32x16 acc;
#pragma unroll
          for (int i = 0; i < 16; ++i) acc[i] = 0.f;
          cs_mma<true>(acc, L + (p ? CS_U : CS_Z), L + CS_VMT, ti, tj, r32, hi);
          unsigned char* op = outp + (p ? 16384 : 24576) + ((ti * 2 + tj) * 64 + C.lane) * 32;
          u32x4 o0, o1; o0.x = pk2(acc[0], acc[1]); o0.y = pk2(acc[2], acc[3]); o0.z = pk2(acc[4], acc[5]); o0.w = pk2(acc[6], acc[7]);
          o1.x = pk2(acc[8], acc[9]); o1.y = pk2(acc[10], acc[11]); o1.z = pk2(acc[12], acc[13]); o1.w = pk2(acc[14], acc[15]);
          *(u32x4*)op = o0; *(u32x4*)(op + 16) = o1; }
        CS_BAR();
    }
}
__device__ __forceinline__ void phase_csb(const Ctx& C, const Args& A, int l) {
    if ((int)blockIdx.x >= CS_UNITS) { conv_items(C, A, l + 1, ((int)blockIdx.x - CS_UNITS) * NWAVES + C.wave, (C.G - CS_UNITS) * NWAVES, true, false, true); return; }
    const unsigned char* CHK = A.ws + WS_CHK;
    LAS unsigned char* L = C.lds;
    const int r32 = C.lane & 31, hi = C.lane >> 5;
    const bool isS = C.wave < 4; const int ti = (C.wave >> 1) & 1, tj = C.wave & 1;
    for (int unit = blockIdx.x; unit < CS_UNITS; unit += C.G) {
        const int d = unit & 1, h = (unit >> 1) % 12, b = unit / 24;
        float* Y = (float*)(A.ws + WS_Y) + (size_t)d * MROWS * 768;
        for (int i = C.tid; i < 2 * CS_MAT / 4; i += NTHR) ((LAS unsigned*)L)[i] = 0u;
        CS_BAR();
        bf16x8 afA[4], afB[4], afC[4]; u32x4 cA0, cA1, cB0, cB1, cC0, cC1;
#define CSB_LOAD(A4, C0, C1, ch_) do { const unsigned char* op_ = CHK + ((size_t)unit * CS_NCH + (ch_)) * 32768; \
            const unsigned char* am_ = op_ + (isS ? 0 : 8192) + (ti * 4 * 64 + C.lane) * 16;     \
            _Pragma("unroll") for (int ks = 0; ks < 4; ++ks) A4[ks] = *(const bf16x8*)(am_ + ks * 1024); \
            const unsigned char* cp_ = op_ + (isS ? 16384 : 24576) + ((ti * 2 + tj) * 64 + C.lane) * 32; C0 = *(const u32x4*)cp_; C1 = *(const u32x4*)(cp_ + 16); } while (0)
#define CSB_STEP(A4, C0, C1, ch_) do { \
            const LAS unsigned char* Sb = L + ((ch_) & 1) * CS_MAT; LAS unsigned char* Sn = L + (((ch_) + 1) & 1) * CS_MAT; \
            f32x16 acc; \
            acc[0] = bflo(C0.x); acc[1] = bfhi(C0.x); acc[2] = bflo(C0.y); acc[3] = bfhi(C0.y); acc[4] = bflo(C0.z); acc[5] = bfhi(C0.z); acc[6] = bflo(C0.w); acc[7] = bfhi(C0.w); \
            acc[8] = bflo(C1.x); acc[9] = bfhi(C1.x); acc[10] = bflo(C1.y); acc[11] = bfhi(C1.y); acc[12] = bflo(C1.z); acc[13] = bfhi(C1.z); acc[14] = bflo(C1.w); acc[15] = bfhi(C1.w); \
            const LAS unsigned char* bp = Sb + (tj * 32 + r32) * (CSP * 2) + hi * 16; \
            _Pragma("unroll") for (int ks = 0; ks < 4; ++ks) acc = __builtin_amdgcn_mfma_f32_32x32x16_bf16(A4[ks], *(const LAS bf16x8*)(bp + ks * 32), acc, 0, 0, 0); \
            if (isS) { cs_store_t(Sn, acc, ti, tj, r32, hi); }     \
            else {     \
                const int step0 = (ch_) * CS_L; const int sgn = d ? -1 : 1; \
                const int row0 = (step0 < CTXL) ? (NLAT + b * CTXL + (d ? CTXL - 1 - step0 : step0)) : (b * TT + (d ? TT - 1 - (step0 - CTXL) : step0 - CTXL)); \
                float* yp = Y + (size_t)(row0 + sgn * (ti * 32 + 4 * hi)) * 768 + h * 64 + tj * 32 + r32; const long ys = (long)sgn * 768; \
                _Pragma("unroll") for (int reg = 0; reg < 16; ++reg) yp[ys * ((reg & 3) + 8 * (reg >> 2))] = acc[reg]; } \
            CS_BAR(); } while (0)
        CSB_LOAD(afA, cA0, cA1, 0); CSB_LOAD(afB, cB0, cB1, 1);
        static_assert(CS_NCH % 3 == 0, "chunk loop is unrolled by three");
        for (int ch = 0; ch < CS_NCH; ch += 3) {
            if (ch == 0) CSB_LOAD(afC, cC0, cC1, 2);
            CSB_STEP(afA, cA0, cA1, ch);     if (ch + 3 < CS_NCH) CSB_LOAD(afA, cA0, cA1, ch + 3);
            CSB_STEP(afB, cB0, cB1, ch + 1); if (ch + 4 < CS_NCH) CSB_LOAD(afB, cB0, cB1, ch + 4);
            CSB_STEP(afC, cC0, cC1, ch + 2); if (ch + 5 < CS_NCH) CSB_LOAD(afC, cC0, cC1, ch + 5);
        }
        CS_BAR();
    }
#undef CSB_LOAD
#undef CSB_STEP
}

#undef CS_BAR
struct Ef2Row { f32x4 y0[3], y1[3]; u32x2 r[3], v[3], k0[3], k1[3], g[3]; };
__device__ __forceinline__ void ef2_load(Ef2Row& R, const float* Y0, const float* Y1, const unsigned char* SCN, const bf16_t* G, int row, int lane) {
#pragma unroll
    for (int it = 0; it < 3; ++it) { const int c = it * 256 + 4 * lane, head = c >> 6, kx = c & 63;
        R.y0[it] = *(const f32x4*)(Y0 + (size_t)row * 768 + c); R.y1[it] = *(const f32x4*)(Y1 + (size_t)row * 768 + c);
        const unsigned char* base = SCN + (size_t)(row * 12 + head) * SC_REC + kx * 2;
        R.r[it] = *(const u32x2*)(base + SC_R); R.v[it] = *(const u32x2*)(base + SC_V); R.k0[it] = *(const u32x2*)(base + SC_KR); R.k1[it] = *(const u32x2*)(base + SC_KR + 256);
        R.g[it] = *(const u32x2*)(G + (size_t)row * 768 + c); }
}
__device__ __forceinline__ void phase_ef2(const Ctx& C, const Args& A, int l) {
    const int i2 = l >> 1; unsigned char* ws = A.ws;
    const unsigned char* SCN = ws + WS_SCN; const float* Y0 = (const float*)(ws + WS_Y); const float* Y1 = Y0 + (size_t)MROWS * 768;
    const bf16_t* G = (const bf16_t*)(ws + WS_G); bf16_t* A2 = (bf16_t*)(ws + WS_A2);
    const float* rb = A.in[I_RBON] + (size_t)i2 * 768; const float* gg = A.in[I_GNG] + (size_t)i2 * 768; const float* gb = A.in[I_GNB] + (size_t)i2 * 768;
    f32x4 rbr[3], ggr[3], gbr[3];
#pragma unroll
    for (int it = 0; it < 3; ++it) { const int c = it * 256 + 4 * C.lane; rbr[it] = *(const f32x4*)(rb + c); ggr[it] = *(const f32x4*)(gg + c); gbr[it] = *(const f32x4*)(gb + c); }
    Ef2Row Rn;
    if (C.gw < MROWS) ef2_load(Rn, Y0, Y1, SCN, G, C.gw, C.lane);
    for (int row = C.gw; row < MROWS; row += C.NGW) {
        const Ef2Row R = Rn;
        { const int nr = row + C.NGW < MROWS ? row + C.NGW : row; ef2_load(Rn, Y0, Y1, SCN, G, nr, C.lane); }
#pragma unroll
        for (int it = 0; it < 3; ++it) {
            const int c = it * 256 + 4 * C.lane;
            const f32x4 y = R.y0[it] + R.y1[it];
            const float mean = sum16((y[0] + y[1]) + (y[2] + y[3])) * (1.f / 64.f);
            const f32x4 dd = y - mean;
            const float var = sum16((dd[0] * dd[0] + dd[1] * dd[1]) + (dd[2] * dd[2] + dd[3] * dd[3])) * (1.f / 64.f);
            const float rstd = rsqrtf(var + GN_EPS);
            const f32x4 r = bf4(R.r[it]), v = bf4(R.v[it]), k0 = bf4(R.k0[it]), k1 = bf4(R.k1[it]);
            const f32x4 t = r * (k0 + k1) * 0.5f * rbr[it];
            const float bs = sum16((t[0] + t[1]) + (t[2] + t[3]));
            const f32x4 yn = dd * rstd * ggr[it] + gbr[it];
            const f32x4 g = bf4(R.g[it]);
            st4bf(A2 + (size_t)row * DM + 256 + c, g * (yn + v * bs));
        }
    }
}

__device__ __forceinline__ void phase_of1(const Ctx& C, const Args& A, int l) {
    const int i2 = l >> 1; unsigned char* ws = A.ws;
    const bf16_t* P = (const bf16_t*)(ws + WS_P); bf16_t* A2 = (bf16_t*)(ws + WS_A2); bf16_t* VT = (bf16_t*)(ws + WS_VT);
    const float* lng = A.in[I_GLNG] + (size_t)i2 * 256; const float* lnb = A.in[I_GLNB] + (size_t)i2 * 256;
    const float* gws = A.in[I_GWS] + (size_t)i2 * 4 * 128 * 128; const float* gbs = A.in[I_GBS] + (size_t)i2 * 4 * 128;
    LAS bf16_t* vt = (LAS bf16_t*)C.lds;
    LAS bf16_t* uL = (LAS bf16_t*)C.lds;
    LAS bf16_t* vT = (LAS bf16_t*)(C.lds + 128 * 528);
    const int r32 = C.lane & 31, hi = C.lane >> 5;
    for (int it = blockIdx.x; it < 256 + 8 * 7; it += C.G) {
        const bool isctx = it >= 256; const int uc = isctx ? (it - 256) / 7 : 0, pc = isctx ? (it - 256) % 7 : 0; const int u = it;
        const int b = isctx ? (uc >> 1) : (u >> 6), pos0 = isctx ? (uc & 1) * 128 : (u & 63) * 128;
        const int row0 = isctx ? NLAT + b * CTXL + pos0 : b * TT + pos0, L0 = isctx ? pos0 : CTXL + pos0;
        const int hh0 = isctx ? pc : 0, hh1 = isctx ? (pc < 6 ? pc + 1 : 0) : 6; const bool doC = !isctx || pc == 6;
        u32x4 pv[4];
        if (hh0 < hh1) {
#pragma unroll
            for (int i = 0; i < 4; ++i) { const int piece = C.tid + NTHR * i, r = piece >> 4, part = piece & 15; pv[i] = *(const u32x4*)(P + (size_t)(row0 + r) * P_LD + 1536 + hh0 * 128 + part * 8); } }
        for (int hh = hh0; hh < hh1; ++hh) {
#pragma unroll
            for (int i = 0; i < 4; ++i) { const int piece = C.tid + NTHR * i, r = piece >> 4, part = piece & 15;
                *(LAS u32x4*)(vt + r * 136 + part * 8) = pv[i]; }
            __syncthreads();
            if (hh + 1 < hh1) {
#pragma unroll
                for (int i = 0; i < 4; ++i) { const int piece = C.tid + NTHR * i, r = piece >> 4, part = piece & 15; pv[i] = *(const u32x4*)(P + (size_t)(row0 + r) * P_LD + 1536 + (hh + 1) * 128 + part * 8); } }
#pragma unroll
            for (int i = 0; i < 4; ++i) { const int item = C.tid + NTHR * i, d = item >> 4, tg = item & 15; const LAS bf16_t* s = vt + (tg * 8) * 136 + d;
                u32x4 o; o.x = (unsigned)s[0] | ((unsigned)s[136] << 16); o.y = (unsigned)s[2 * 136] | ((unsigned)s[3 * 136] << 16);
                o.z = (unsigned)s[4 * 136] | ((unsigned)s[5 * 136] << 16); o.w = (unsigned)s[6 * 136] | ((unsigned)s[7 * 136] << 16);
                *(u32x4*)(VT + ((size_t)(b * 6 + hh) * 128 + d) * LKEYS + L0 + tg * 8) = o; }
            __syncthreads();
        }
        if (doC) {
        const f32x4 lngr = *(const f32x4*)(lng + 4 * C.lane), lnbr = *(const f32x4*)(lnb + 4 * C.lane);
        u32x2 nxu, nxr;
        { const bf16_t* pr = P + (size_t)(row0 + C.wave) * P_LD + 2304 + 4 * C.lane; nxu = *(const u32x2*)pr; nxr = *(const u32x2*)(pr + 256); }
        for (int r = C.wave; r < 128; r += NWAVES) {
            const int c4 = 4 * C.lane;
            const f32x4 ur = bf4(nxu), raw = bf4(nxr);
            if (r + NWAVES < 128) { const bf16_t* pr = P + (size_t)(row0 + r + NWAVES) * P_LD + 2304 + c4; nxu = *(const u32x2*)pr; nxr = *(const u32x2*)(pr + 256); }
            { const f32x4 gu = {gelu_erf(ur[0]), gelu_erf(ur[1]), gelu_erf(ur[2]), gelu_erf(ur[3])}; u32x2 o; o.x = pk2(gu[0], gu[1]); o.y = pk2(gu[2], gu[3]); *(LAS u32x2*)(uL + r * 264 + c4) = o; }
            const f32x4 gv = {gelu_erf(raw[0]), gelu_erf(raw[1]), gelu_erf(raw[2]), gelu_erf(raw[3])};
            const float mean = wave_sum((gv[0] + gv[1]) + (gv[2] + gv[3])) * (1.f / 256.f); const f32x4 dd = gv - mean;
            const float var = wave_sum((dd[0] * dd[0] + dd[1] * dd[1]) + (dd[2] * dd[2] + dd[3] * dd[3])) * (1.f / 256.f); const float rstd = rsqrtf(var + LN_EPS);
            const f32x4 o = dd * rstd * lngr + lnbr;
#pragma unroll
            for (int k = 0; k < 4; ++k) vT[(c4 + k) * 136 + r] = (bf16_t)f2bf(o[k]);
        }
        __syncthreads();
        {
            const int g = C.wave >> 1, cblk = C.wave & 1, cc = g * 64 + cblk * 32 + r32;
            for (int pblk = 0; pblk < 4; ++pblk) {
                f32x16 acc;
#pragma unroll
                for (int i = 0; i < 16; ++i) acc[i] = 0.f;
                const float* wrow = gws + ((size_t)g * 128 + pblk * 32 + r32) * 128 + 8 * hi;
#pragma unroll
                for (int ks = 0; ks < 8; ++ks) { const f32x4 w0 = *(const f32x4*)(wrow + ks * 16), w1 = *(const f32x4*)(wrow + ks * 16 + 4);
                    u32x4 au; au.x = pk2(w0[0], w0[1]); au.y = pk2(w0[2], w0[3]); au.z = pk2(w1[0], w1[1]); au.w = pk2(w1[2], w1[3]);
                    const bf16x8 bf = *(const LAS bf16x8*)(vT + cc * 136 + ks * 16 + 8 * hi);
                    acc = __builtin_amdgcn_mfma_f32_32x32x16_bf16(__builtin_bit_cast(bf16x8, au), bf, acc, 0, 0, 0); }
#pragma unroll
                for (int reg = 0; reg < 16; ++reg) { const int p = pblk * 32 + crow(reg, hi);
                    const float uu = bf2f(uL[p * 264 + cc]); const float mixed = acc[reg] + gbs[g * 128 + p];
                    uL[p * 264 + cc] = (bf16_t)f2bf(uu * mixed); }
            }
        }
        __syncthreads();
#pragma unroll
        for (int i = 0; i < 8; ++i) { const int piece = C.tid + NTHR * i, r = piece >> 5, part = piece & 31;
            *(u32x4*)(A2 + (size_t)(row0 + r) * DM + 768 + part * 8) = *(const LAS u32x4*)(uL + r * 264 + part * 8); }
        __syncthreads();
        }
    }
}

__device__ __forceinline__ void phase_attn(const Ctx& C, const Args& A, int l) {
    const int i2 = l >> 1; unsigned char* ws = A.ws;
    const bf16_t* Q = (const bf16_t*)(ws + WS_Q); const bf16_t* KA = (const bf16_t*)(ws + WS_KA); const bf16_t* VT = (const bf16_t*)(ws + WS_VT); bf16_t* A2 = (bf16_t*)(ws + WS_A2);
    const float lam_init = 0.8f - 0.6f * expf(-0.3f * (float)l);
    float s1 = 0.f, s2 = 0.f;
    for (int j = 0; j < 64; ++j) { s1 += A.in[I_LQ1][i2 * 64 + j] * A.in[I_LK1][i2 * 64 + j]; s2 += A.in[I_LQ2][i2 * 64 + j] * A.in[I_LK2][i2 * 64 + j]; }
    const float lam = expf(s1) - expf(s2) + lam_init;
    const float* subg = A.in[I_SUBG] + (size_t)i2 * 128;
    const int r32 = C.lane & 31, hi = C.lane >> 5, map = C.wave >> 2, qw = C.wave & 3;
    LAS unsigned char* Kt = C.lds; LAS unsigned char* Vt = C.lds + 2 * 16384; LAS float* xch = (LAS float*)C.lds;
    const int NU = 1536 + (l == 1 ? 48 : 0);
    for (int n = C.vcu; n < NU; n += C.G) {
        int bh, qt; bool isctx = false;
        if (n < 1536) { const int round = n >> 8, slot = n & 255; bh = (slot >> 5) * 3 + (round >> 1); qt = (round & 1) * 32 + (slot & 31); }
        else { isctx = true; bh = (n - 1536) >> 1; qt = (n - 1536) & 1; }
        const int b = bh / 6, h = bh % 6;
        const int qrow0 = isctx ? NLAT + b * CTXL + qt * 128 : b * TT + qt * 128;
        const int NT = isctx ? CTXL / 64 : LKEYS / 64;
        const bf16_t* Kb = KA + (size_t)b * LKEYS * 768 + h * 128;
        const bf16_t* Vb = VT + (size_t)(b * 6 + h) * 128 * LKEYS;
        bf16x8 qf[4];
        { const bf16_t* qp = Q + (size_t)(qrow0 + qw * 32 + r32) * 768 + h * 128 + map * 64 + 8 * hi;
#pragma unroll
          for (int ks = 0; ks < 4; ++ks) qf[ks] = *(const bf16x8*)(qp + ks * 16); }
        f32x16 O[4];
#pragma unroll
        for (int d = 0; d < 4; ++d)
#pragma unroll
            for (int i = 0; i < 16; ++i) O[d][i] = 0.f;
        float m = 0.f, lsum = 0.f;
        unsigned ksrc[2], vsrc[2];
#pragma unroll
        for (int i = 0; i < 2; ++i) { const int row = 4 * (2 * C.wave + i) + (C.lane >> 4), x = row & 15, pi = x < 4 ? x : x < 8 ? x + 4 : x < 12 ? x - 4 : x;
            ksrc[i] = (unsigned)(((row & ~15) + pi) * 768 + (((C.lane & 15) ^ x) * 8));
            const int d = 8 * (2 * C.wave + i) + (C.lane >> 3); vsrc[i] = (unsigned)(d * LKEYS + (((C.lane & 7) ^ ((d >> 1) & 7)) * 8)); }
#define AT_DMA_K(tt, slot) do { _Pragma("unroll") for (int i = 0; i < 2; ++i) __builtin_amdgcn_global_load_lds((const unsigned*)(Kb + (size_t)(tt) * 64 * 768 + ksrc[i]), (LAS unsigned*)(Kt + (slot) * 16384 + (2 * C.wave + i) * 1024), 16, 0, 0); } while (0)
#define AT_DMA_V(tt, slot) do { _Pragma("unroll") for (int i = 0; i < 2; ++i) __builtin_amdgcn_global_load_lds((const unsigned*)(Vb + (size_t)(tt) * 64 + vsrc[i]), (LAS unsigned*)(Vt + (slot) * 16384 + (2 * C.wave + i) * 1024), 16, 0, 0); } while (0)
#define AT_BAR() asm volatile("s_waitcnt vmcnt(0) lgkmcnt(0)\n\ts_barrier" ::: "memory")
#define AT_SB() __builtin_amdgcn_sched_barrier(0)
        const int ksw = r32 & 15, vsw = (r32 >> 1) & 7;
#define AT_QK(P0, P1, ks_) do { const float nm_ = -m; _Pragma("unroll") for (int i = 0; i < 16; ++i) { P0[i] = nm_; P1[i] = nm_; } \
            const LAS unsigned char* kbp_ = Kt + (ks_) * 16384 + r32 * 256; \
            _Pragma("unroll") for (int ks = 0; ks < 4; ++ks) { const int co_ = ((map * 8 + ks * 2 + hi) ^ ksw) * 16; \
                P0 = __builtin_amdgcn_mfma_f32_32x32x16_bf16(*(const LAS bf16x8*)(kbp_ + co_), qf[ks], P0, 0, 0, 0); P1 = __builtin_amdgcn_mfma_f32_32x32x16_bf16(*(const LAS bf16x8*)(kbp_ + 32 * 256 + co_), qf[ks], P1, 0, 0, 0); } } while (0)
#define AT_LDV(dst, vs_, d) do { _Pragma("unroll") for (int kst = 0; kst < 4; ++kst) dst[kst] = *(const LAS u32x4*)(Vt + (vs_) * 16384 + ((d) * 32 + r32) * 128 + (((kst * 2 + hi) ^ vsw) * 16)); } while (0)
#define AT_PV(src, d) do { _Pragma("unroll") for (int kst = 0; kst < 4; ++kst) O[d] = __builtin_amdgcn_mfma_f32_32x32x16_bf16(__builtin_bit_cast(bf16x8, src[kst]), pb[kst], O[d], 0, 0, 0); } while (0)
#define AT_SOFTPV(P0, P1, N0, N1, first, hasn, vs_) do { \
            asm volatile("s_nop 15\n\ts_nop 7" : "+v"(P0), "+v"(P1)); \
            float mx = max3f(P0[0], P0[1], P1[0]), mx2 = max3f(P0[2], P0[3], P1[1]); mx = max3f(mx, P1[2], P1[3]); \
            _Pragma("unroll") for (int i = 4; i < 16; i += 4) { mx = max3f(mx, P0[i], P0[i + 1]); mx2 = max3f(mx2, P0[i + 2], P0[i + 3]); mx = max3f(mx, P1[i], P1[i + 1]); mx2 = max3f(mx2, P1[i + 2], P1[i + 3]); } \
            mx = fmaxf(mx, mx2); \
            { auto rr = __builtin_amdgcn_permlane32_swap(__float_as_uint(mx), __float_as_uint(mx), false, false); mx = fmaxf(__uint_as_float(rr[0]), __uint_as_float(rr[1])); } \
            if ((first) || __any(mx > 8.f)) { const float dl = (first) ? mx : fmaxf(mx, 0.f); const float sc = __builtin_amdgcn_exp2f(-dl); lsum *= sc; \
                _Pragma("unroll") for (int d = 0; d < 4; ++d) _Pragma("unroll") for (int i = 0; i < 16; ++i) O[d][i] *= sc; \
                _Pragma("unroll") for (int i = 0; i < 16; ++i) { P0[i] -= dl; P1[i] -= dl; } \
                if (hasn) { asm volatile("s_nop 15\n\ts_nop 7" : "+v"(N0), "+v"(N1)); _Pragma("unroll") for (int i = 0; i < 16; ++i) { N0[i] -= dl; N1[i] -= dl; } } \
                m += dl; } \
            float ps = 0.f, ps2 = 0.f; \
            _Pragma("unroll") for (int i = 0; i < 16; ++i) { P0[i] = __builtin_amdgcn_exp2f(P0[i]); P1[i] = __builtin_amdgcn_exp2f(P1[i]); ps += P0[i]; ps2 += P1[i]; } \
            lsum += ps + ps2; \
            bf16x8 pb[4]; \
            { u32x4 w; w.x = pk2(P0[0], P0[1]); w.y = pk2(P0[2], P0[3]); w.z = pk2(P0[4], P0[5]); w.w = pk2(P0[6], P0[7]); pb[0] = __builtin_bit_cast(bf16x8, w); \
              w.x = pk2(P0[8], P0[9]); w.y = pk2(P0[10], P0[11]); w.z = pk2(P0[12], P0[13]); w.w = pk2(P0[14], P0[15]); pb[1] = __builtin_bit_cast(bf16x8, w); \
              w.x = pk2(P1[0], P1[1]); w.y = pk2(P1[2], P1[3]); w.z = pk2(P1[4], P1[5]); w.w = pk2(P1[6], P1[7]); pb[2] = __builtin_bit_cast(bf16x8, w); \
              w.x = pk2(P1[8], P1[9]); w.y = pk2(P1[10], P1[11]); w.z = pk2(P1[12], P1[13]); w.w = pk2(P1[14], P1[15]); pb[3] = __builtin_bit_cast(bf16x8, w); } \
            u32x4 va[4]; \
            AT_LDV(va, vs_, 0); AT_SB(); AT_PV(va, 0); AT_SB(); AT_LDV(va, vs_, 1); AT_SB(); AT_PV(va, 1); AT_SB(); AT_LDV(va, vs_, 2); AT_SB(); AT_PV(va, 2); AT_SB(); AT_LDV(va, vs_, 3); AT_SB(); AT_PV(va, 3); AT_SB(); } while (0)
        f32x16 pA0, pA1, pB0, pB1;
        AT_DMA_K(0, 0); AT_DMA_V(0, 0); AT_DMA_K(1, 1);
        AT_BAR();
        AT_QK(pA0, pA1, 0);
        asm volatile("s_waitcnt lgkmcnt(0)\n\ts_barrier" ::: "memory");
        for (int t = 0; t < NT; t += 2) {
            if (t + 2 < NT) AT_DMA_K(t + 2, 0);
            AT_DMA_V(t + 1, 1);
            AT_SB(); AT_QK(pB0, pB1, 1); AT_SB();
            AT_SOFTPV(pA0, pA1, pB0, pB1, t == 0, true, 0);
            AT_BAR();
            if (t + 3 < NT) AT_DMA_K(t + 3, 1);
            if (t + 2 < NT) AT_DMA_V(t + 2, 0);
            AT_SB(); if (t + 2 < NT) { AT_QK(pA0, pA1, 0); } AT_SB();
            AT_SOFTPV(pB0, pB1, pA0, pA1, false, t + 2 < NT, 1);
            AT_BAR();
        }
#undef AT_DMA_K
#undef AT_DMA_V
#undef AT_BAR
#undef AT_SB
#undef AT_QK
#undef AT_LDV
#undef AT_PV
#undef AT_SOFTPV
        const float ltot = lsum + __shfl_xor(lsum, 32);
        const float invl = 1.f / ltot;
        if (map == 1) { const float f = lam * invl;
#pragma unroll
            for (int d = 0; d < 4; ++d)
#pragma unroll
                for (int i = 0; i < 16; ++i) xch[(qw * 64 + d * 16 + i) * 64 + C.lane] = O[d][i] * f; }
        __syncthreads();
        if (map == 0) { float ss = 0.f;
#pragma unroll
            for (int d = 0; d < 4; ++d)
#pragma unroll
                for (int i = 0; i < 16; ++i) { const float o = O[d][i] * invl - xch[(qw * 64 + d * 16 + i) * 64 + C.lane]; O[d][i] = o; ss += o * o; }
            ss += __shfl_xor(ss, 32);
            const float rn = rsqrtf(ss * (1.f / 128.f) + RMS_EPS) * (1.f - lam_init);
            bf16_t* orow = A2 + (size_t)(qrow0 + qw * 32 + r32) * DM + h * 128;
#pragma unroll
            for (int d = 0; d < 4; ++d)
#pragma unroll
                for (int g4 = 0; g4 < 4; ++g4) { const int dd = 32 * d + 8 * g4 + 4 * hi; const f32x4 sg = *(const f32x4*)(subg + dd);
                    const f32x4 v = {O[d][4 * g4] * rn * sg[0], O[d][4 * g4 + 1] * rn * sg[1], O[d][4 * g4 + 2] * rn * sg[2], O[d][4 * g4 + 3] * rn * sg[3]};
                    st4bf(orow + dd, v); } }
        __syncthreads();
    }
}

__device__ __forceinline__ void phase_rt(const Ctx& C, const Args& A, int l) {
    unsigned char* ws = A.ws; float* X = (float*)(ws + WS_X); bf16_t* H = (bf16_t*)(ws + WS_H); float* AFF = (float*)(ws + WS_AFF);
    const float* MOD = (const float*)(ws + WS_MOD) + (size_t)l * 5 * 6144;
    const float* lng = A.in[I_LNG] + (size_t)(l * 2 + 0) * DM; const float* lnb = A.in[I_LNB] + (size_t)(l * 2 + 0) * DM;
    LAS float* wrs = (LAS float*)C.lds;
    { const float* wr = A.in[I_WR] + (size_t)l * DM * 16; for (int i = C.tid; i < DM * 16; i += NTHR) wrs[(i & 15) * 1024 + (i >> 4)] = wr[i]; }
    __syncthreads();
    const int row0 = (int)(((long)C.gw * MROWS) / C.NGW), row1 = (int)(((long)(C.gw + 1) * MROWS) / C.NGW);
    f32x4 lngr[4], lnbr[4], scr[4], shr[4]; int cmi = -1;
#pragma unroll
    for (int j = 0; j < 4; ++j) { const int col = 4 * C.lane + 256 * j; lngr[j] = *(const f32x4*)(lng + col); lnbr[j] = *(const f32x4*)(lnb + col); scr[j] = lngr[j]; shr[j] = lngr[j]; }
    f32x4 xn[4];
    if (row0 < row1) {
#pragma unroll
        for (int j = 0; j < 4; ++j) xn[j] = *(const f32x4*)(X + (size_t)row0 * DM + 4 * C.lane + 256 * j); }
    for (int row = row0; row < row1; ++row) {
        const int mi = row_mi(row);
        if (mi != cmi) { cmi = mi; const float* md = MOD + mi * 6144;
#pragma unroll
            for (int j = 0; j < 4; ++j) { const int col = 4 * C.lane + 256 * j; scr[j] = *(const f32x4*)(md + 4 * DM + col) + 1.f; shr[j] = *(const f32x4*)(md + 3 * DM + col); } }
        f32x4 x[4]; float s = 0.f;
#pragma unroll
        for (int j = 0; j < 4; ++j) { x[j] = xn[j]; s += (x[j][0] + x[j][1]) + (x[j][2] + x[j][3]); }
        if (row + 1 < row1) {
#pragma unroll
            for (int j = 0; j < 4; ++j) xn[j] = *(const f32x4*)(X + (size_t)(row + 1) * DM + 4 * C.lane + 256 * j); }
        const float mean = wave_sum(s) * (1.f / DM); float s2 = 0.f;
#pragma unroll
        for (int j = 0; j < 4; ++j) { x[j] = x[j] - mean; s2 += (x[j][0] * x[j][0] + x[j][1] * x[j][1]) + (x[j][2] * x[j][2] + x[j][3] * x[j][3]); }
        const float rstd = rsqrtf(wave_sum(s2) * (1.f / DM) + LN_EPS);
        float v[16];
#pragma unroll
        for (int e = 0; e < 16; ++e) v[e] = 0.f;
#pragma unroll
        for (int j = 0; j < 4; ++j) { const int col = 4 * C.lane + 256 * j;
            const f32x4 x1 = x[j] * rstd * lngr[j] + lnbr[j];
            *(f32x4*)(X + (size_t)row * DM + col) = x1;
            const f32x4 h = x1 * scr[j] + shr[j];
            st4bf(H + (size_t)row * DM + col, h);
#pragma unroll
            for (int e = 0; e < 16; ++e) { const f32x4 w = *(const LAS f32x4*)(wrs + e * 1024 + col); v[e] += (h[0] * w[0] + h[1] * w[1]) + (h[2] * w[2] + h[3] * w[3]); }
            __builtin_amdgcn_sched_barrier(0); }
#pragma unroll
        for (int i = 0; i < 8; ++i) { const float send = (C.lane & 32) ? v[i] : v[i + 8], keep = (C.lane & 32) ? v[i + 8] : v[i]; v[i] = keep + __shfl_xor(send, 32); }
#pragma unroll
        for (int i = 0; i < 4; ++i) { const float send = (C.lane & 16) ? v[i] : v[i + 4], keep = (C.lane & 16) ? v[i + 4] : v[i]; v[i] = keep + __shfl_xor(send, 16); }
#pragma unroll
        for (int i = 0; i < 2; ++i) { const float send = (C.lane & 8) ? v[i] : v[i + 2], keep = (C.lane & 8) ? v[i + 2] : v[i]; v[i] = keep + __shfl_xor(send, 8); }
        { const float send = (C.lane & 4) ? v[0] : v[1], keep = (C.lane & 4) ? v[1] : v[0]; v[0] = keep + __shfl_xor(send, 4); }
        float z = v[0]; z += __shfl_xor(z, 1); z += __shfl_xor(z, 2);
        float mx = z;
#pragma unroll
        for (int o = 4; o < 64; o <<= 1) mx = fmaxf(mx, __shfl_xor(mx, o));
        const float ex = expf(z - mx); float sm = ex;
#pragma unroll
        for (int o = 4; o < 64; o <<= 1) sm += __shfl_xor(sm, o);
        if ((C.lane & 3) == 0) AFF[(size_t)row * 16 + (C.lane >> 2)] = ex / sm;
    }
}

__device__ __forceinline__ void phase_tk(const Ctx& C, const Args& A) {
    unsigned char* ws = A.ws; const float* AFF = (const float*)(ws + WS_AFF); int* SLOT = (int*)(ws + WS_SLOT); int* IDX = (int*)(ws + WS_IDX); float* GATE = (float*)(ws + WS_GATE);
    LAS unsigned* key = (LAS unsigned*)C.lds;
    LAS unsigned* hist = key + 8192;
    LAS unsigned* scn = hist + 256;
    LAS unsigned* wtot = scn + 256;
    LAS unsigned* bc = wtot + 8;
    for (int u = blockIdx.x; u < 128; u += C.G) {
        const bool isctx = u >= 64; const int uu = u & 63, b = uu >> 4, e = uu & 15;
        const int n = isctx ? CTXL : TT, cap = isctx ? CAP_C : CAP_L;
        const int row0 = isctx ? NLAT + b * CTXL : b * TT;
        const int slot0 = e * ESLOTS + (isctx ? 4 * CAP_L + b * CAP_C : b * CAP_L);
        for (int i = C.tid; i < n; i += NTHR) key[i] = __float_as_uint(AFF[(size_t)(row0 + i) * 16 + e]);
        unsigned prefix = 0u, pmask = 0u; int need = cap;
        for (int pass = 0; pass < 4; ++pass) {
            const int shift = 24 - 8 * pass;
            if (C.tid < 256) hist[C.tid] = 0u;
            __syncthreads();
            for (int i = C.tid; i < n; i += NTHR) { const unsigned k = key[i]; if ((k & pmask) == prefix) __hip_atomic_fetch_add(&hist[(k >> shift) & 255u], 1u, __ATOMIC_RELAXED, __HIP_MEMORY_SCOPE_WORKGROUP); }
            __syncthreads();
            if (C.tid < 256) scn[C.tid] = hist[C.tid];
            __syncthreads();
            for (int off = 1; off < 256; off <<= 1) {
                unsigned a = 0u; if (C.tid < 256 && C.tid + off < 256) a = scn[C.tid + off];
                __syncthreads();
                if (C.tid < 256) scn[C.tid] += a;
                __syncthreads();
            }
            if (C.tid < 256) { const unsigned above = (C.tid < 255) ? scn[C.tid + 1] : 0u;
                if (scn[C.tid] >= (unsigned)need && above < (unsigned)need) { bc[0] = (unsigned)C.tid; bc[1] = (unsigned)need - above; } }
            __syncthreads();
            prefix |= bc[0] << shift; pmask |= 255u << shift; need = (int)bc[1];
            __syncthreads();
        }
        const int per = (n + NTHR - 1) / NTHR; const int i0 = C.tid * per;
        unsigned cg = 0u, ce = 0u;
        for (int j = 0; j < per; ++j) { const int i = i0 + j; if (i < n) { const unsigned k = key[i]; cg += (k > prefix); ce += (k == prefix); } }
        unsigned pk = cg | (ce << 16), inc = pk;
#pragma unroll
        for (int o = 1; o < 64; o <<= 1) { const unsigned t = __shfl_up(inc, o); if (C.lane >= o) inc += t; }
        if (C.lane == 63) wtot[C.wave] = inc;
        __syncthreads();
        unsigned wbase = 0u;
        for (int w = 0; w < C.wave; ++w) wbase += wtot[w];
        const unsigned excl = wbase + inc - pk;
        unsigned rg = excl & 0xffffu, re = excl >> 16;
        const int ngt = cap - need;
        for (int j = 0; j < per; ++j) { const int i = i0 + j; if (i < n) { const unsigned k = key[i]; int pos = -1;
            if (k > prefix) { pos = (int)rg; ++rg; } else if (k == prefix) { if ((int)re < need) pos = ngt + (int)re; ++re; }
            const int row = row0 + i;
            if (pos >= 0) { IDX[slot0 + pos] = row; GATE[slot0 + pos] = __uint_as_float(k); SLOT[(size_t)row * 16 + e] = slot0 + pos; }
            else SLOT[(size_t)row * 16 + e] = -1; } }
        if (isctx && b == 0 && C.tid < ESLOTS - 4224) { IDX[e * ESLOTS + 4224 + C.tid] = 0; GATE[e * ESLOTS + 4224 + C.tid] = 0.f; }
        __syncthreads();
    }
}

__device__ __forceinline__ void phase_cb(const Ctx& C, const Args& A, int l) {
    unsigned char* ws = A.ws; float* X = (float*)(ws + WS_X); bf16_t* H = (bf16_t*)(ws + WS_H); const int* SLOT = (const int*)(ws + WS_SLOT); const bf16_t* YE = (const bf16_t*)(ws + WS_YE);
    const float* MOD = (const float*)(ws + WS_MOD) + (size_t)l * 5 * 6144; const float* MODN = MOD + 5 * 6144;
    const float* lng = A.in[I_LNG] + (size_t)(l * 2 + 1) * DM; const float* lnb = A.in[I_LNB] + (size_t)(l * 2 + 1) * DM;
    const int row0 = (int)(((long)C.gw * MROWS) / C.NGW), row1 = (int)(((long)(C.gw + 1) * MROWS) / C.NGW);
    f32x4 lngr[4], lnbr[4], gfr[4], nsc[4], nsh[4]; int cmi = -1;
#pragma unroll
    for (int j = 0; j < 4; ++j) { const int col = 4 * C.lane + 256 * j; lngr[j] = *(const f32x4*)(lng + col); lnbr[j] = *(const f32x4*)(lnb + col); gfr[j] = lngr[j]; nsc[j] = lngr[j]; nsh[j] = lngr[j]; }
    int svn = -1; f32x4 xn[4];
    if (row0 < row1) { svn = SLOT[(size_t)row0 * 16 + (C.lane & 15)];
#pragma unroll
        for (int j = 0; j < 4; ++j) xn[j] = *(const f32x4*)(X + (size_t)row0 * DM + 4 * C.lane + 256 * j); }
    for (int row = row0; row < row1; ++row) {
        const int mi = row_mi(row);
        if (mi != cmi) { cmi = mi; const float* md = MOD + mi * 6144; const float* mn = MODN + mi * 6144;
#pragma unroll
            for (int j = 0; j < 4; ++j) { const int col = 4 * C.lane + 256 * j; gfr[j] = *(const f32x4*)(md + 5 * DM + col);
                if (l < DEPTH - 1) { nsc[j] = *(const f32x4*)(mn + DM + col) + 1.f; nsh[j] = *(const f32x4*)(mn + col); } } }
        const int sv = svn;
        unsigned mask = (unsigned)__ballot(sv >= 0) & 0xffffu;
        f32x4 acc[4];
#pragma unroll
        for (int j = 0; j < 4; ++j) acc[j] = (f32x4){0.f, 0.f, 0.f, 0.f};
        u32x2 y0[4], y1[4]; bool h0 = false, h1 = false;
        if (mask) { const int e = __builtin_ctz(mask); mask &= mask - 1; h0 = true; const int sl = __builtin_amdgcn_readlane(sv, e);
#pragma unroll
            for (int j = 0; j < 4; ++j) y0[j] = *(const u32x2*)(YE + (size_t)sl * DM + 4 * C.lane + 256 * j); }
        if (mask) { const int e = __builtin_ctz(mask); mask &= mask - 1; h1 = true; const int sl = __builtin_amdgcn_readlane(sv, e);
#pragma unroll
            for (int j = 0; j < 4; ++j) y1[j] = *(const u32x2*)(YE + (size_t)sl * DM + 4 * C.lane + 256 * j); }
        f32x4 x[4];
#pragma unroll
        for (int j = 0; j < 4; ++j) x[j] = xn[j];
        if (row + 1 < row1) { svn = SLOT[(size_t)(row + 1) * 16 + (C.lane & 15)];
#pragma unroll
            for (int j = 0; j < 4; ++j) xn[j] = *(const f32x4*)(X + (size_t)(row + 1) * DM + 4 * C.lane + 256 * j); }
        if (h0) {
#pragma unroll
            for (int j = 0; j < 4; ++j) acc[j] += (f32x4){__uint_as_float(y0[j].x << 16), __uint_as_float(y0[j].x & 0xffff0000u), __uint_as_float(y0[j].y << 16), __uint_as_float(y0[j].y & 0xffff0000u)}; }
        if (h1) {
#pragma unroll
            for (int j = 0; j < 4; ++j) acc[j] += (f32x4){__uint_as_float(y1[j].x << 16), __uint_as_float(y1[j].x & 0xffff0000u), __uint_as_float(y1[j].y << 16), __uint_as_float(y1[j].y & 0xffff0000u)}; }
        while (mask) { const int e = __builtin_ctz(mask); mask &= mask - 1; const int sl = __builtin_amdgcn_readlane(sv, e);
#pragma unroll
            for (int j = 0; j < 4; ++j) acc[j] += ld4bf(YE + (size_t)sl * DM + 4 * C.lane + 256 * j); }
        float sm = 0.f;
#pragma unroll
        for (int j = 0; j < 4; ++j) { x[j] = x[j] * ALPHA_DN + gfr[j] * acc[j];
            sm += (x[j][0] + x[j][1]) + (x[j][2] + x[j][3]); }
        const float mean = wave_sum(sm) * (1.f / DM); float s2 = 0.f;
#pragma unroll
        for (int j = 0; j < 4; ++j) { x[j] = x[j] - mean; s2 += (x[j][0] * x[j][0] + x[j][1] * x[j][1]) + (x[j][2] * x[j][2] + x[j][3] * x[j][3]); }
        const float rstd = rsqrtf(wave_sum(s2) * (1.f / DM) + LN_EPS);
#pragma unroll
        for (int j = 0; j < 4; ++j) { const int col = 4 * C.lane + 256 * j;
            const f32x4 x2 = x[j] * rstd * lngr[j] + lnbr[j];
            *(f32x4*)(X + (size_t)row * DM + col) = x2;
            if (l < DEPTH - 1) { st4bf(H + (size_t)row * DM + col, x2 * nsc[j] + nsh[j]); }
            else if (row < NLAT) *(f32x4*)(A.out + (size_t)row * DM + col) = x2; }
    }
}


#ifndef GEMM_NOINLINE
#define GEMM_NOINLINE 0
#endif
#if GEMM_NOINLINE
#define GEMM_FN __device__ __noinline__
#else
#define GEMM_FN __device__ __forceinline__
#endif
GEMM_FN void gphase_in(LAS unsigned char* lds, unsigned char* ws, int nN, int G) {
    int bx = blockIdx.x; asm volatile("" : "+s"(bx), "+s"(G));
    pg8::Gemm g{(const bf16_t*)(ws + WS_H), (const bf16_t*)(ws + WS_WIN), DM}; pg8::Order<0> S; S.init(MROWS / 256, nN, G, bx, nullptr, 0);
    pg8::EpiBf16 E{(bf16_t*)(ws + WS_P), P_LD}; pg8::gemm_phase(lds, g, S, E); }
GEMM_FN void gphase_in_odd(LAS unsigned char* lds, unsigned char* ws, int G) {
    int bx = blockIdx.x; asm volatile("" : "+s"(bx), "+s"(G));
    pg8::Gemm g{(const bf16_t*)(ws + WS_H), (const bf16_t*)(ws + WS_WIN), DM}; pg8::Order<0> S; S.init(MROWS / 256, D_IN_ODD / 256, G, bx, nullptr, 0);
    pg8::EpiOdd E{(bf16_t*)(ws + WS_P), (bf16_t*)(ws + WS_Q), (bf16_t*)(ws + WS_KA), (const float*)(ws + WS_ROPE)}; pg8::gemm_phase(lds, g, S, E); }
GEMM_FN void gphase_lora(LAS unsigned char* lds, unsigned char* ws, const float* d0, const float* a0, const float* kal, int G) {
    int bx = blockIdx.x; asm volatile("" : "+s"(bx), "+s"(G));
    pg8::Gemm g{(const bf16_t*)(ws + WS_LIN), (const bf16_t*)(ws + WS_WLORA), LORA_K}; pg8::Order<0> S; S.init(MROWS / 256, LORA_N / 256, G, bx, nullptr, 0);
    pg8::EpiLora E{ws + WS_SCN, (bf16_t*)(ws + WS_G), d0, a0, kal}; pg8::gemm_phase(lds, g, S, E); }
GEMM_FN void gphase_out(LAS unsigned char* lds, unsigned char* ws, const float* modl, int G) {
    int bx = blockIdx.x; asm volatile("" : "+s"(bx), "+s"(G));
    pg8::Gemm g{(const bf16_t*)(ws + WS_A2), (const bf16_t*)(ws + WS_WOUT), DM}; pg8::Order<0> S; S.init(MROWS / 256, DM / 256, G, bx, nullptr, 0);
    pg8::EpiRes E{(float*)(ws + WS_X), modl}; pg8::gemm_phase(lds, g, S, E); }
GEMM_FN void gphase_e1(LAS unsigned char* lds, unsigned char* ws, int G, int l) {
    int bx = blockIdx.x; asm volatile("" : "+s"(bx), "+s"(G));
    pg8::Gemm g{(const bf16_t*)(ws + WS_H), (const bf16_t*)(ws + WS_WE13 + (size_t)(l & 1) * WE13_BYTES), DM}; pg8::EpiSwiGLU E{(bf16_t*)(ws + WS_HID)};
    pg8::OrderExp<1> S; S.init(4096 / 256, G, bx, (const int*)(ws + WS_IDX), (long)4096 * DM); pg8::gemm_phase(lds, g, S, E); }
GEMM_FN void gphase_e2(LAS unsigned char* lds, unsigned char* ws, int G, int l) {
    int bx = blockIdx.x; asm volatile("" : "+s"(bx), "+s"(G));
    pg8::Gemm g{(const bf16_t*)(ws + WS_HID), (const bf16_t*)(ws + WS_WE2 + (size_t)(l & 1) * WE2_BYTES), D_EXP}; pg8::EpiYE E{(bf16_t*)(ws + WS_YE), (const float*)(ws + WS_GATE)};
    pg8::OrderExp<2> S; S.init(DM / 256, G, bx, nullptr, (long)DM * D_EXP); pg8::gemm_phase(lds, g, S, E); }

constexpr int NSLOT = 13;
constexpr int NSTEP = 1 + DEPTH * NSLOT;
__global__ void __launch_bounds__(NTHR, 2) mk_fwd(Args KA) {
    extern __shared__ __attribute__((aligned(16))) unsigned char lds_raw[];
    volatile LAS unsigned* MISC = (volatile LAS unsigned*)((LAS unsigned char*)lds_raw + LDS_MISC);
    if (threadIdx.x < 16) MISC[threadIdx.x] = 0u;
    if (threadIdx.x == 0) { LAS unsigned long long* tb = (LAS unsigned long long*)((LAS unsigned char*)lds_raw + LDS_PTAB);
#pragma unroll
        for (int i = 0; i < 37; ++i) tb[i] = (unsigned long long)KA.in[i];
        tb[37] = (unsigned long long)KA.out; tb[38] = (unsigned long long)KA.ws; }
    __syncthreads();
    const int lo = KA.lo, hi = KA.hi;
    unsigned bar_x = 0;
    if (hi - lo > 1) { const XcdBarrier b0 = xcd_barrier_post((unsigned*)(KA.ws + WS_CTL), MISC); bar_x = b0.x; }
#ifndef PH_MASK
#define PH_MASK 0xFFFFFF
#endif
#ifndef REP_MASK
#define REP_MASK 0
#endif
#define PH_BIT(k) (((k) == 0) ? 0 : 1 + ((k) - 1) % NSLOT + (((k) - 1) % NSLOT >= 2 && ((k) - 1) % NSLOT <= 3 && odd ? 12 : 0))
#define RUN(k, ...) do { if (((PH_MASK >> PH_BIT(k)) & 1) && lo <= (k) && (k) < hi) { const int nrep = ((REP_MASK >> PH_BIT(k)) & 1) ? 2 : 1; \
        _Pragma("unroll 1") for (int rep = 0; rep < nrep; ++rep) { \
        Ctx C; mkctx(C, (LAS unsigned char*)lds_raw); Args A; ldargs(A, (LAS unsigned char*)lds_raw); unsigned char* ws = A.ws; \
        const float* MODL = (const float*)(ws + WS_MOD) + (size_t)l * 5 * 6144; (void)MODL; \
        __VA_ARGS__; if ((k) + 1 < hi || rep + 1 < nrep) { XcdBarrier bar; bar.bar = (unsigned*)(ws + WS_CTL); bar.x = bar_x; bar.st = MISC; xcd_barrier(bar); } } } } while (0)
    { const bool odd = false; const int l = 0; RUN(0, { phase_init(C, A); __syncthreads(); conv_items(C, A, 0, C.gw, C.NGW, true, true, true); }); }
#pragma unroll 1
    for (int l = 0; l < DEPTH; ++l) {
        const int sb = 1 + l * NSLOT; const bool odd = l & 1;
        if (!(CHUNKED_SCAN && odd)) { RUN(sb + 0, { phase_conv(C, A, l); if (l == 0) phase_modh(C, A, 0); }); }
        if (odd) { RUN(sb + 1, gphase_in_odd(C.lds, ws, C.G)); } else { RUN(sb + 1, gphase_in(C.lds, ws, D_IN_EVEN_PAD / 256, C.G)); }
        if (!odd) {
            RUN(sb + 2, phase_ef1(C, A, l));
            RUN(sb + 3, { const int i2 = l >> 1; gphase_lora(C.lds, ws, A.in[I_D0] + (size_t)i2 * 2 * 768, A.in[I_A0] + (size_t)i2 * 2 * 768, A.in[I_KAL] + (size_t)i2 * 768, C.G); });
#if CHUNKED_SCAN
            RUN(sb + 4, phase_csa(C, A));
            RUN(sb + 5, phase_csb(C, A, l));
#else
            RUN(sb + 4, phase_scan(C, A));
#endif
            RUN(sb + 6, phase_ef2(C, A, l));
        } else {
            RUN(sb + 2, phase_of1(C, A, l));
            RUN(sb + 3, phase_attn(C, A, l));
        }
        RUN(sb + 7, gphase_out(C.lds, ws, MODL, C.G));
        RUN(sb + 8, phase_rt(C, A, l));
        RUN(sb + 9, phase_tk(C, A));
        RUN(sb + 10, gphase_e1(C.lds, ws, C.G, l));
        RUN(sb + 11, gphase_e2(C.lds, ws, C.G, l));
        RUN(sb + 12, { phase_cb(C, A, l); if (CHUNKED_SCAN && !odd && l + 1 < DEPTH) { __syncthreads(); conv_items(C, A, l + 1, C.gw, C.NGW, false, true, false); } });
    }
#undef RUN
}

#ifdef PHASE_PROBE
#define PROBE_PRE extern __shared__ __attribute__((aligned(16))) unsigned char lds_raw[]; Ctx C; mkctx(C, (LAS unsigned char*)lds_raw); unsigned char* ws = A.ws; (void)ws;
__global__ void __launch_bounds__(NTHR, 2) pr_init(Args A) { PROBE_PRE phase_init(C, A); }
__global__ void __launch_bounds__(NTHR, 2) pr_conv(Args A) { PROBE_PRE phase_conv(C, A, A.lo); }
__global__ void __launch_bounds__(NTHR, 2) pr_modh(Args A) { PROBE_PRE phase_modh(C, A, A.lo); }
__global__ void __launch_bounds__(NTHR, 2) pr_ef1(Args A) { PROBE_PRE phase_ef1(C, A, A.lo); }
__global__ void __launch_bounds__(NTHR, 2) pr_scan(Args A) { PROBE_PRE phase_scan(C, A); }
__global__ void __launch_bounds__(NTHR, 2) pr_ef2(Args A) { PROBE_PRE phase_ef2(C, A, A.lo); }
__global__ void __launch_bounds__(NTHR, 2) pr_csa(Args A) { PROBE_PRE phase_csa(C, A); }
__global__ void __launch_bounds__(NTHR, 2) pr_csb(Args A) { PROBE_PRE phase_csb(C, A, A.lo); }
__global__ void __launch_bounds__(NTHR, 2) pr_of1(Args A) { PROBE_PRE phase_of1(C, A, A.lo); }
__global__ void __launch_bounds__(NTHR, 2) pr_attn(Args A) { PROBE_PRE phase_attn(C, A, A.lo); }
__global__ void __launch_bounds__(NTHR, 2) pr_rt(Args A) { PROBE_PRE phase_rt(C, A, A.lo); }
__global__ void __launch_bounds__(NTHR, 2) pr_tk(Args A) { PROBE_PRE phase_tk(C, A); }
__global__ void __launch_bounds__(NTHR, 2) pr_cb(Args A) { PROBE_PRE phase_cb(C, A, A.lo); }
__global__ void __launch_bounds__(NTHR, 2) pr_gemm_in(Args A) { PROBE_PRE pg8::Gemm g{(const bf16_t*)(ws + WS_H), (const bf16_t*)(ws + WS_WIN), DM}; pg8::Order<0> S; S.init(MROWS / 256, A.lo, C.G, (int)blockIdx.x, nullptr, 0);
                      pg8::EpiBf16 E{(bf16_t*)(ws + WS_P), P_LD}; pg8::gemm_phase(C.lds, g, S, E); }
__global__ void __launch_bounds__(NTHR, 2) pr_gemm_lora(Args A) { PROBE_PRE pg8::Gemm g{(const bf16_t*)(ws + WS_LIN), (const bf16_t*)(ws + WS_WLORA), LORA_K}; pg8::Order<0> S; S.init(MROWS / 256, LORA_N / 256, C.G, (int)blockIdx.x, nullptr, 0);
                          const int i2 = A.lo; pg8::EpiLora E{ws + WS_SCN, (bf16_t*)(ws + WS_G), A.in[I_D0] + (size_t)i2 * 2 * 768, A.in[I_A0] + (size_t)i2 * 2 * 768, A.in[I_KAL] + (size_t)i2 * 768};
                          pg8::gemm_phase(C.lds, g, S, E); }
__global__ void __launch_bounds__(NTHR, 2) pr_gemm_out(Args A) { PROBE_PRE pg8::Gemm g{(const bf16_t*)(ws + WS_A2), (const bf16_t*)(ws + WS_WOUT), DM}; pg8::Order<0> S; S.init(MROWS / 256, DM / 256, C.G, (int)blockIdx.x, nullptr, 0);
                      pg8::EpiRes E{(float*)(ws + WS_X), (const float*)(ws + WS_MOD)}; pg8::gemm_phase(C.lds, g, S, E); }
__global__ void __launch_bounds__(NTHR, 2) pr_gemm_e1(Args A) { PROBE_PRE pg8::Gemm g{(const bf16_t*)(ws + WS_H), (const bf16_t*)(ws + WS_WE13), DM}; pg8::Order<1> S; S.init(NEXP * 17, 4096 / 256, C.G, (int)blockIdx.x, (const int*)(ws + WS_IDX), (long)4096 * DM);
                      pg8::EpiSwiGLU E{(bf16_t*)(ws + WS_HID)}; pg8::gemm_phase(C.lds, g, S, E); }
__global__ void __launch_bounds__(NTHR, 2) pr_gemm_e2(Args A) { PROBE_PRE pg8::Gemm g{(const bf16_t*)(ws + WS_HID), (const bf16_t*)(ws + WS_WE2), D_EXP}; pg8::Order<2> S; S.init(NEXP * 17, DM / 256, C.G, (int)blockIdx.x, nullptr, (long)DM * D_EXP);
                       pg8::EpiYE E{(bf16_t*)(ws + WS_YE), (const float*)(ws + WS_GATE)}; pg8::gemm_phase(C.lds, g, S, E); }
#endif

extern "C" void kernel_launch(void* const* d_in, const int* in_sizes, int n_in, void* d_out, int out_size, void* d_ws, size_t ws_size, hipStream_t stream) {
    static int grid = 0;
    if (grid == 0) {
        if (n_in != 37 || out_size != NLAT * DM || ws_size < WS_END) { fprintf(stderr, "kernel_launch: unexpected shapes: n_in %d out %d ws %zu (need %zu)\n", n_in, out_size, ws_size, (size_t)WS_END); grid = -1; return; }
        int dev = 0, cus = 0, per_cu = 0;
        if (hipGetDevice(&dev) != hipSuccess || hipDeviceGetAttribute(&cus, hipDeviceAttributeMultiprocessorCount, dev) != hipSuccess) { grid = -1; return; }
        if (hipFuncSetAttribute((const void*)mk_fwd, hipFuncAttributeMaxDynamicSharedMemorySize, LDS_BYTES) != hipSuccess) { fprintf(stderr, "kernel_launch: hipFuncSetAttribute failed\n"); grid = -1; return; }
        if (hipOccupancyMaxActiveBlocksPerMultiprocessor(&per_cu, (const void*)mk_fwd, NTHR, LDS_BYTES) != hipSuccess || per_cu < 1) fprintf(stderr, "kernel_launch: occupancy query reports %d\n", per_cu);
        (void)hipGetLastError();
        grid = cus;
    }
    if (grid < 0) return;
    (void)hipMemsetAsync((char*)d_ws + WS_CTL, 0, CTL_BYTES, stream);
    Args a{};
    for (int i = 0; i < 37; ++i) a.in[i] = (const float*)d_in[i];
    a.out = (float*)d_out; a.ws = (unsigned char*)d_ws;
#if MK_MULTI
    for (int k = 0; k < NSTEP; ++k) {
        if (k >= 1) { const int l = (k - 1) / NSLOT, s = (k - 1) % NSLOT; if ((l & 1) && ((s >= 4 && s <= 6) || (CHUNKED_SCAN && s == 0))) continue; if (!(l & 1) && !CHUNKED_SCAN && s == 5) continue; }
        a.lo = k; a.hi = k + 1;
        hipLaunchKernelGGL(mk_fwd, dim3(grid), dim3(NTHR), LDS_BYTES, stream, a);
    }
#else
    a.lo = 0; a.hi = NSTEP;
    hipLaunchKernelGGL(mk_fwd, dim3(grid), dim3(NTHR), LDS_BYTES, stream, a);
#endif
    const hipError_t le = hipPeekAtLastError();
    if (le != hipSuccess) fprintf(stderr, "kernel_launch: launch failed: %s\n", hipGetErrorName(le));
}
```

Before: 11.74 ms.

## Drop residual stream copies, defer first LayerNorm, and speed up radix-select scan

The initial copy of x/ctx into the fp32 residual workspace is removed. The modulation phase and the first output-projection epilogue now read the raw inputs directly. The post-mixer LayerNorm no longer writes the normalized residual. It stores only per-row mean/rstd, and the FFN residual phase re-applies that normalization on the fly. The last layer also skips the residual write. Separately, the radix-select histogram scan is rewritten as a wave-shuffle prefix sum with fewer block barriers, LoRA epilogue parameters are hoisted, and a modulation GEMV loop is unrolled further. Together these cut several full fp32 passes over the activations and some synchronization, at the cost of extra recomputation and more register pressure.

```diff
diff --git a/kernel.hip b/kernel.hip
--- a/kernel.hip
+++ b/kernel.hip
@@ -356,11 +356,12 @@
     }
 };
 struct EpiRes {
-    float* X; const float* modl;
+    float* X; const float* modl; const float* xin; const float* cin;
     __device__ __forceinline__ void operator()(const f32x4 (&acc)[2][2][4][2], const Unit& u, int wr, int wc, int fr, int fq) const {
         const int row0 = u.pm * BM + wr * 64 + fr, col0 = u.pn * BM + wc * 32 + 4 * fq;
         const int mi = (u.pm * BM < NLAT) ? (u.pm * BM) / TT : 4;
         const float* gate = modl + mi * 6144 + 2 * DM;
+        const float* rsrc = (u.pm * BM < NLAT) ? xin : cin - (size_t)NLAT * DM;
         f32x4 gv[2][2];
 #pragma unroll
         for (int bj = 0; bj < 2; ++bj)
@@ -369,7 +370,7 @@
 #pragma unroll
         for (int ai = 0; ai < 2; ++ai) { f32x4 xr[4][2][2];
 #pragma unroll
-            for (int m = 0; m < 4; ++m) { const float* rowp = X + (size_t)(row0 + ai * HALF + m * 16) * DM + col0;
+            for (int m = 0; m < 4; ++m) { const float* rowp = rsrc + (size_t)(row0 + ai * HALF + m * 16) * DM + col0;
 #pragma unroll
                 for (int bj = 0; bj < 2; ++bj)
 #pragma unroll
@@ -421,13 +422,20 @@
     __device__ __forceinline__ void operator()(const f32x4 (&acc)[2][2][4][2], const Unit& u, int wr, int wc, int fr, int fq) const {
         const int row0 = u.pm * BM + wr * 64 + fr;
         const int seg = u.pn / 3, cb = (u.pn % 3) * BM + wc * 32 + 4 * fq;
+        f32x4 par0[2][2], par1[2][2];
+#pragma unroll
+        for (int bj = 0; bj < 2; ++bj)
+#pragma unroll
+            for (int n = 0; n < 2; ++n) { const int col = cb + bj * HALF + n * 16; par0[bj][n] = (f32x4){0.f, 0.f, 0.f, 0.f}; par1[bj][n] = par0[bj][n];
+                if (seg < 2) par0[bj][n] = *(const f32x4*)(decay0 + seg * 768 + col);
+                else if (seg < 4) { par0[bj][n] = *(const f32x4*)(a0 + (seg - 2) * 768 + col); par1[bj][n] = *(const f32x4*)(kalpha + col); } }
 #pragma unroll
         for (int bj = 0; bj < 2; ++bj)
 #pragma unroll
             for (int n = 0; n < 2; ++n) {
                 const int col = cb + bj * HALF + n * 16, head = col >> 6, kx = col & 63;
                 if (seg < 2) {
-                    const f32x4 d0 = *(const f32x4*)(decay0 + seg * 768 + col);
+                    const f32x4 d0 = par0[bj][n];
 #pragma unroll
                     for (int ai = 0; ai < 2; ++ai)
 #pragma unroll
@@ -437,7 +445,7 @@
                             *(f32x4*)(SCN + (size_t)(row * 12 + head) * SC_REC + SC_W + seg * 256 + kx * 4) = w; __builtin_amdgcn_sched_barrier(0); }
                 } else if (seg < 4) {
                     const int d = seg - 2;
-                    const f32x4 a00 = *(const f32x4*)(a0 + d * 768 + col), kal = *(const f32x4*)(kalpha + col);
+                    const f32x4 a00 = par0[bj][n], kal = par1[bj][n];
                     u32x2 kkr[2][4], ksr[2][4];
 #pragma unroll
                     for (int ai = 0; ai < 2; ++ai)
@@ -501,8 +509,8 @@
         const int l = it / 48, cg = it % 48, col = cg * 128 + j;
         const float* W = A.in[I_WMOD] + (size_t)l * DM * 6144 + col;
         float a0 = 0.f, a1 = 0.f, a2 = 0.f, a3 = 0.f, a4 = 0.f;
-#pragma unroll 4
-        for (int k = kp * 256; k < kp * 256 + 256; ++k) { const float w = W[(size_t)k * 6144]; a0 += sv[k] * w; a1 += sv[1024 + k] * w; a2 += sv[2048 + k] * w; a3 += sv[3072 + k] * w; a4 += sv[4096 + k] * w; }
+#pragma unroll 32
+        for (int k = kp * 256; k < kp * 256 + 256; ++k) { const float w = W[(size_t)k * 6144];     a0 += sv[k] * w; a1 += sv[1024 + k] * w; a2 += sv[2048 + k] * w; a3 += sv[3072 + k] * w; a4 += sv[4096 + k] * w; }
         red[(kp * 5 + 0) * 128 + j] = a0; red[(kp * 5 + 1) * 128 + j] = a1; red[(kp * 5 + 2) * 128 + j] = a2; red[(kp * 5 + 3) * 128 + j] = a3; red[(kp * 5 + 4) * 128 + j] = a4;
         __syncthreads();
         for (int o = C.tid; o < 5 * 128; o += NTHR) { const int v = o >> 7, jj = o & 127; const int cc = cg * 128 + jj;
@@ -513,10 +521,6 @@
     if (blockIdx.x == C.G - 1) { float* rope = (float*)(ws + WS_ROPE);
         for (int i = C.tid; i < 192 * 16; i += NTHR) { const int pos = i >> 4, j = i & 15; const float ang = (float)(pos < 128 ? pos : pos - 128) * powf(10000.f, -(float)j * (1.f / 16.f));
             rope[i] = cosf(ang); rope[192 * 16 + i] = sinf(ang); } }
-    f32x4* X4 = (f32x4*)(ws + WS_X);
-    const f32x4* x4 = (const f32x4*)A.in[I_X]; const f32x4* c4 = (const f32x4*)A.in[I_CTX];
-    const size_t nl = (size_t)NLAT * DM / 4, nc = (size_t)NCTX * DM / 4;
-    for (size_t i = (size_t)blockIdx.x * NTHR + C.tid; i < nl + nc; i += (size_t)C.G * NTHR) X4[i] = (i < nl) ? x4[i] : c4[i - nl];
 }
 
 __device__ __forceinline__ void transpose_item(const float* W, int ldw, int k0, int n0, bf16_t* WT, int ldt, int drow0, LAS float* scr, int lane) {
@@ -581,12 +585,29 @@
 }
 
 __device__ __forceinline__ void phase_modh(const Ctx& C, const Args& A, int l) {
-    const float* X = (const float*)(A.ws + WS_X); bf16_t* H = (bf16_t*)(A.ws + WS_H); const float* MOD = (const float*)(A.ws + WS_MOD) + (size_t)l * 5 * 6144;
-    for (int row = C.gw; row < MROWS; row += C.NGW) {
-        const float* md = MOD + row_mi(row) * 6144;
-#pragma unroll
-        for (int j = 0; j < 4; ++j) { const int col = 4 * C.lane + 256 * j; const f32x4 x = *(const f32x4*)(X + (size_t)row * DM + col), sh = *(const f32x4*)(md + col), sc = *(const f32x4*)(md + DM + col);
-            const f32x4 h = x * (sc + 1.f) + sh; u32x2 o; o.x = pk2(h[0], h[1]); o.y = pk2(h[2], h[3]); *(u32x2*)(H + (size_t)row * DM + col) = o; }
+    bf16_t* H = (bf16_t*)(A.ws + WS_H); const float* MOD = (const float*)(A.ws + WS_MOD) + (size_t)l * 5 * 6144;
+    const float* xin = A.in[I_X]; const float* cin = A.in[I_CTX] - (size_t)NLAT * DM;
+#define MODH_SRC(row_) (((row_) < NLAT ? xin : cin) + (size_t)(row_) * DM)
+    const int row0 = (int)(((long)C.gw * MROWS) / C.NGW), row1 = (int)(((long)(C.gw + 1) * MROWS) / C.NGW);
+    f32x4 shr[4], scr_[4], xn[4]; int cmi = -1;
+    if (row0 < row1) {
+#pragma unroll
+        for (int j = 0; j < 4; ++j) xn[j] = *(const f32x4*)(MODH_SRC(row0) + 4 * C.lane + 256 * j); }
+#pragma unroll
+    for (int j = 0; j < 4; ++j) { shr[j] = (f32x4){0.f, 0.f, 0.f, 0.f}; scr_[j] = shr[j]; }
+    for (int row = row0; row < row1; ++row) {
+        const int mi = row_mi(row);
+        if (mi != cmi) { cmi = mi; const float* md = MOD + mi * 6144;
+#pragma unroll
+            for (int j = 0; j < 4; ++j) { const int col = 4 * C.lane + 256 * j; shr[j] = *(const f32x4*)(md + col); scr_[j] = *(const f32x4*)(md + DM + col) + 1.f; } }
+        f32x4 x[4];
+#pragma unroll
+        for (int j = 0; j < 4; ++j) x[j] = xn[j];
+        if (row + 1 < row1) {
+#pragma unroll
+            for (int j = 0; j < 4; ++j) xn[j] = *(const f32x4*)(MODH_SRC(row + 1) + 4 * C.lane + 256 * j); }
+#pragma unroll
+        for (int j = 0; j < 4; ++j) { const int col = 4 * C.lane + 256 * j; const f32x4 h = x[j] * scr_[j] + shr[j]; u32x2 o; o.x = pk2(h[0], h[1]); o.y = pk2(h[2], h[3]); *(u32x2*)(H + (size_t)row * DM + col) = o; }
     }
 }
 
@@ -1194,7 +1215,7 @@
 }
 
 __device__ __forceinline__ void phase_rt(const Ctx& C, const Args& A, int l) {
-    unsigned char* ws = A.ws; float* X = (float*)(ws + WS_X); bf16_t* H = (bf16_t*)(ws + WS_H); float* AFF = (float*)(ws + WS_AFF);
+    unsigned char* ws = A.ws; float* X = (float*)(ws + WS_X); bf16_t* H = (bf16_t*)(ws + WS_H); float* AFF = (float*)(ws + WS_AFF); float* STAT = (float*)(ws + WS_P);
     const float* MOD = (const float*)(ws + WS_MOD) + (size_t)l * 5 * 6144;
     const float* lng = A.in[I_LNG] + (size_t)(l * 2 + 0) * DM; const float* lnb = A.in[I_LNB] + (size_t)(l * 2 + 0) * DM;
     LAS float* wrs = (LAS float*)C.lds;
@@ -1223,13 +1244,13 @@
 #pragma unroll
         for (int j = 0; j < 4; ++j) { x[j] = x[j] - mean; s2 += (x[j][0] * x[j][0] + x[j][1] * x[j][1]) + (x[j][2] * x[j][2] + x[j][3] * x[j][3]); }
         const float rstd = rsqrtf(wave_sum(s2) * (1.f / DM) + LN_EPS);
+        if (C.lane == 0) *(f32x2*)(STAT + (size_t)row * 2) = (f32x2){mean, rstd};
         float v[16];
 #pragma unroll
         for (int e = 0; e < 16; ++e) v[e] = 0.f;
 #pragma unroll
         for (int j = 0; j < 4; ++j) { const int col = 4 * C.lane + 256 * j;
             const f32x4 x1 = x[j] * rstd * lngr[j] + lnbr[j];
-            *(f32x4*)(X + (size_t)row * DM + col) = x1;
             const f32x4 h = x1 * scr[j] + shr[j];
             st4bf(H + (size_t)row * DM + col, h);
 #pragma unroll
@@ -1273,16 +1294,16 @@
             __syncthreads();
             for (int i = C.tid; i < n; i += NTHR) { const unsigned k = key[i]; if ((k & pmask) == prefix) __hip_atomic_fetch_add(&hist[(k >> shift) & 255u], 1u, __ATOMIC_RELAXED, __HIP_MEMORY_SCOPE_WORKGROUP); }
             __syncthreads();
-            if (C.tid < 256) scn[C.tid] = hist[C.tid];
-            __syncthreads();
-            for (int off = 1; off < 256; off <<= 1) {
-                unsigned a = 0u; if (C.tid < 256 && C.tid + off < 256) a = scn[C.tid + off];
+            {
+                const unsigned hd = (C.tid < 256) ? hist[255 - C.tid] : 0u; unsigned inc = hd;
+#pragma unroll
+                for (int o = 1; o < 64; o <<= 1) { const unsigned t = __shfl_up(inc, o); if (C.lane >= o) inc += t; }
+                if (C.tid < 256 && C.lane == 63) wtot[C.wave] = inc;
                 __syncthreads();
-                if (C.tid < 256) scn[C.tid] += a;
-                __syncthreads();
+                if (C.tid < 256) { unsigned base = 0u; for (int w = 0; w < C.wave; ++w) base += wtot[w];
+                    const unsigned incl = base + inc, above = incl - hd;
+                    if (incl >= (unsigned)need && above < (unsigned)need) { bc[0] = (unsigned)(255 - C.tid); bc[1] = (unsigned)need - above; } }
             }
-            if (C.tid < 256) { const unsigned above = (C.tid < 255) ? scn[C.tid + 1] : 0u;
-                if (scn[C.tid] >= (unsigned)need && above < (unsigned)need) { bc[0] = (unsigned)C.tid; bc[1] = (unsigned)need - above; } }
             __syncthreads();
             prefix |= bc[0] << shift; pmask |= 255u << shift; need = (int)bc[1];
             __syncthreads();
@@ -1314,12 +1335,14 @@
     unsigned char* ws = A.ws; float* X = (float*)(ws + WS_X); bf16_t* H = (bf16_t*)(ws + WS_H); const int* SLOT = (const int*)(ws + WS_SLOT); const bf16_t* YE = (const bf16_t*)(ws + WS_YE);
     const float* MOD = (const float*)(ws + WS_MOD) + (size_t)l * 5 * 6144; const float* MODN = MOD + 5 * 6144;
     const float* lng = A.in[I_LNG] + (size_t)(l * 2 + 1) * DM; const float* lnb = A.in[I_LNB] + (size_t)(l * 2 + 1) * DM;
+    const float* lng1 = A.in[I_LNG] + (size_t)(l * 2 + 0) * DM; const float* lnb1 = A.in[I_LNB] + (size_t)(l * 2 + 0) * DM; const float* STAT = (const float*)(ws + WS_P);
     const int row0 = (int)(((long)C.gw * MROWS) / C.NGW), row1 = (int)(((long)(C.gw + 1) * MROWS) / C.NGW);
-    f32x4 lngr[4], lnbr[4], gfr[4], nsc[4], nsh[4]; int cmi = -1;
-#pragma unroll
-    for (int j = 0; j < 4; ++j) { const int col = 4 * C.lane + 256 * j; lngr[j] = *(const f32x4*)(lng + col); lnbr[j] = *(const f32x4*)(lnb + col); gfr[j] = lngr[j]; nsc[j] = lngr[j]; nsh[j] = lngr[j]; }
-    int svn = -1; f32x4 xn[4];
-    if (row0 < row1) { svn = SLOT[(size_t)row0 * 16 + (C.lane & 15)];
+    f32x4 lngr[4], lnbr[4], gfr[4], nsc[4], nsh[4], l1g[4], l1b[4]; int cmi = -1;
+#pragma unroll
+    for (int j = 0; j < 4; ++j) { const int col = 4 * C.lane + 256 * j; lngr[j] = *(const f32x4*)(lng + col); lnbr[j] = *(const f32x4*)(lnb + col); gfr[j] = lngr[j]; nsc[j] = lngr[j]; nsh[j] = lngr[j];
+        l1g[j] = *(const f32x4*)(lng1 + col); l1b[j] = *(const f32x4*)(lnb1 + col); }
+    int svn = -1; f32x4 xn[4]; f32x2 stn = {0.f, 0.f};
+    if (row0 < row1) { svn = SLOT[(size_t)row0 * 16 + (C.lane & 15)]; stn = *(const f32x2*)(STAT + (size_t)row0 * 2);
 #pragma unroll
         for (int j = 0; j < 4; ++j) xn[j] = *(const f32x4*)(X + (size_t)row0 * DM + 4 * C.lane + 256 * j); }
     for (int row = row0; row < row1; ++row) {
@@ -1340,10 +1363,10 @@
         if (mask) { const int e = __builtin_ctz(mask); mask &= mask - 1; h1 = true; const int sl = __builtin_amdgcn_readlane(sv, e);
 #pragma unroll
             for (int j = 0; j < 4; ++j) y1[j] = *(const u32x2*)(YE + (size_t)sl * DM + 4 * C.lane + 256 * j); }
-        f32x4 x[4];
+        f32x4 x[4]; const f32x2 st = stn;
 #pragma unroll
         for (int j = 0; j < 4; ++j) x[j] = xn[j];
-        if (row + 1 < row1) { svn = SLOT[(size_t)(row + 1) * 16 + (C.lane & 15)];
+        if (row + 1 < row1) { svn = SLOT[(size_t)(row + 1) * 16 + (C.lane & 15)]; stn = *(const f32x2*)(STAT + (size_t)(row + 1) * 2);
 #pragma unroll
             for (int j = 0; j < 4; ++j) xn[j] = *(const f32x4*)(X + (size_t)(row + 1) * DM + 4 * C.lane + 256 * j); }
         if (h0) {
@@ -1357,7 +1380,7 @@
             for (int j = 0; j < 4; ++j) acc[j] += ld4bf(YE + (size_t)sl * DM + 4 * C.lane + 256 * j); }
         float sm = 0.f;
 #pragma unroll
-        for (int j = 0; j < 4; ++j) { x[j] = x[j] * ALPHA_DN + gfr[j] * acc[j];
+        for (int j = 0; j < 4; ++j) { x[j] = ((x[j] - st[0]) * st[1] * l1g[j] + l1b[j]) * ALPHA_DN + gfr[j] * acc[j];
             sm += (x[j][0] + x[j][1]) + (x[j][2] + x[j][3]); }
         const float mean = wave_sum(sm) * (1.f / DM); float s2 = 0.f;
 #pragma unroll
@@ -1366,8 +1389,7 @@
 #pragma unroll
         for (int j = 0; j < 4; ++j) { const int col = 4 * C.lane + 256 * j;
             const f32x4 x2 = x[j] * rstd * lngr[j] + lnbr[j];
-            *(f32x4*)(X + (size_t)row * DM + col) = x2;
-            if (l < DEPTH - 1) { st4bf(H + (size_t)row * DM + col, x2 * nsc[j] + nsh[j]); }
+            if (l < DEPTH - 1) { *(f32x4*)(X + (size_t)row * DM + col) = x2; st4bf(H + (size_t)row * DM + col, x2 * nsc[j] + nsh[j]); }
             else if (row < NLAT) *(f32x4*)(A.out + (size_t)row * DM + col) = x2; }
     }
 }
@@ -1393,10 +1415,10 @@
     int bx = blockIdx.x; asm volatile("" : "+s"(bx), "+s"(G));
     pg8::Gemm g{(const bf16_t*)(ws + WS_LIN), (const bf16_t*)(ws + WS_WLORA), LORA_K}; pg8::Order<0> S; S.init(MROWS / 256, LORA_N / 256, G, bx, nullptr, 0);
     pg8::EpiLora E{ws + WS_SCN, (bf16_t*)(ws + WS_G), d0, a0, kal}; pg8::gemm_phase(lds, g, S, E); }
-GEMM_FN void gphase_out(LAS unsigned char* lds, unsigned char* ws, const float* modl, int G) {
+GEMM_FN void gphase_out(LAS unsigned char* lds, unsigned char* ws, const float* modl, int G, const float* xin, const float* cin) {
     int bx = blockIdx.x; asm volatile("" : "+s"(bx), "+s"(G));
     pg8::Gemm g{(const bf16_t*)(ws + WS_A2), (const bf16_t*)(ws + WS_WOUT), DM}; pg8::Order<0> S; S.init(MROWS / 256, DM / 256, G, bx, nullptr, 0);
-    pg8::EpiRes E{(float*)(ws + WS_X), modl}; pg8::gemm_phase(lds, g, S, E); }
+    pg8::EpiRes E{(float*)(ws + WS_X), modl, xin, cin}; pg8::gemm_phase(lds, g, S, E); }
 GEMM_FN void gphase_e1(LAS unsigned char* lds, unsigned char* ws, int G, int l) {
     int bx = blockIdx.x; asm volatile("" : "+s"(bx), "+s"(G));
     pg8::Gemm g{(const bf16_t*)(ws + WS_H), (const bf16_t*)(ws + WS_WE13 + (size_t)(l & 1) * WE13_BYTES), DM}; pg8::EpiSwiGLU E{(bf16_t*)(ws + WS_HID)};
@@ -1452,7 +1474,7 @@
             RUN(sb + 2, phase_of1(C, A, l));
             RUN(sb + 3, phase_attn(C, A, l));
         }
-        RUN(sb + 7, gphase_out(C.lds, ws, MODL, C.G));
+        RUN(sb + 7, gphase_out(C.lds, ws, MODL, C.G, l == 0 ? A.in[I_X] : (const float*)(ws + WS_X), l == 0 ? A.in[I_CTX] : (const float*)(ws + WS_X) + (size_t)NLAT * DM));
         RUN(sb + 8, phase_rt(C, A, l));
         RUN(sb + 9, phase_tk(C, A));
         RUN(sb + 10, gphase_e1(C.lds, ws, C.G, l));
@@ -1483,7 +1505,7 @@
                           const int i2 = A.lo; pg8::EpiLora E{ws + WS_SCN, (bf16_t*)(ws + WS_G), A.in[I_D0] + (size_t)i2 * 2 * 768, A.in[I_A0] + (size_t)i2 * 2 * 768, A.in[I_KAL] + (size_t)i2 * 768};
                           pg8::gemm_phase(C.lds, g, S, E); }
 __global__ void __launch_bounds__(NTHR, 2) pr_gemm_out(Args A) { PROBE_PRE pg8::Gemm g{(const bf16_t*)(ws + WS_A2), (const bf16_t*)(ws + WS_WOUT), DM}; pg8::Order<0> S; S.init(MROWS / 256, DM / 256, C.G, (int)blockIdx.x, nullptr, 0);
-                      pg8::EpiRes E{(float*)(ws + WS_X), (const float*)(ws + WS_MOD)}; pg8::gemm_phase(C.lds, g, S, E); }
+                      pg8::EpiRes E{(float*)(ws + WS_X), (const float*)(ws + WS_MOD), (const float*)(ws + WS_X), (const float*)(ws + WS_X) + (size_t)NLAT * DM}; pg8::gemm_phase(C.lds, g, S, E); }
 __global__ void __launch_bounds__(NTHR, 2) pr_gemm_e1(Args A) { PROBE_PRE pg8::Gemm g{(const bf16_t*)(ws + WS_H), (const bf16_t*)(ws + WS_WE13), DM}; pg8::Order<1> S; S.init(NEXP * 17, 4096 / 256, C.G, (int)blockIdx.x, (const int*)(ws + WS_IDX), (long)4096 * DM);
                       pg8::EpiSwiGLU E{(bf16_t*)(ws + WS_HID)}; pg8::gemm_phase(C.lds, g, S, E); }
 __global__ void __launch_bounds__(NTHR, 2) pr_gemm_e2(Args A) { PROBE_PRE pg8::Gemm g{(const bf16_t*)(ws + WS_HID), (const bf16_t*)(ws + WS_WE2), D_EXP}; pg8::Order<2> S; S.init(NEXP * 17, DM / 256, C.G, (int)blockIdx.x, nullptr, (long)DM * D_EXP);
```

Result: no change. 11.69 ms (-0.5%).
